# Kernel optimization log

Hardware: AMD Instinct MI355X
Metric: run time of the kernel (lower is better)

The kernel has to match this reference:

```python
"""Hybrid interleaved diffusion / flow-matching trunk over latent tokens with an un-noised context prefix.

Inputs:
  x      (BATCH, SEQ, D_MODEL)      noisy latent tokens, flattened grid (row = t // GRID_W, col = t % GRID_W)
  c      (BATCH, D_MODEL)           per-sample conditioning vector (timestep + pooled condition)
  ctx    (BATCH, CTX_LEN, D_MODEL)  context tokens (no grid, no position)
  c_ctx  (D_MODEL,)                 learned modulation vector used for context tokens instead of c
  plus per-layer weights.
Output: (BATCH, SEQ, D_MODEL) latent stream after DEPTH layers and a final RMSNorm.
Layer i uses token mixer i mod 4: 0 bidirectional RG-LRU, 1 windowed GQA with sink logits,
2 two-dimensional neighbourhood attention, 3 bidirectional S5 diagonal state space.
Every mixer branch carries a SiLU gate path (Mamba-style widening); each layer is one
adaLN-modulated pre-norm sub-layer with a gated residual add.
"""
import math
import jax
import jax.numpy as jnp
from jax import lax


D_MODEL = 1024
BATCH = 8
SEQ = 2048
DEPTH = 4

GRID_W = 64
CTX_LEN = 256
N_MIXERS = 4
EPS = 1e-6
NEG_INF = -1e30
ROPE_BASE = 10000.0
HEAD_DIM = 64

LRU_WIDTH = 1408
LRU_BLOCKS = 16
LRU_BW = LRU_WIDTH // LRU_BLOCKS
CONV_W = 4
LRU_C = 8.0

SWA_HEADS = 16
SWA_KV_HEADS = 4
WINDOW = 128
BLOCK_Q = 128

NA_HEADS = 16
NA_ROWS = 8
NA_COLS = 16

S5_WIDTH = 1024
S5_GROUP = 16
S5_GROUPS = S5_WIDTH // S5_GROUP
S5_STATE = 64


def rmsnorm(x, g):
    xf = x.astype(jnp.float32)
    y = xf * lax.rsqrt(jnp.mean(xf * xf, axis=-1, keepdims=True) + EPS)
    return (y * g.astype(jnp.float32)).astype(x.dtype)


def modulation(vec, w, b):
    m = jax.nn.silu(vec) @ w + b
    shift, scale, gate = jnp.split(m, 3, axis=-1)
    return shift[:, None, :], scale[:, None, :], gate[:, None, :]


def axial_rope(t_len):
    pos = jnp.arange(t_len)
    row = (pos // GRID_W).astype(jnp.float32)
    col = (pos % GRID_W).astype(jnp.float32)
    n_ax = HEAD_DIM // 4
    freqs = ROPE_BASE ** (-jnp.arange(n_ax, dtype=jnp.float32) / n_ax)
    ang = jnp.concatenate([row[:, None] * freqs, col[:, None] * freqs], axis=-1)
    return jnp.cos(ang), jnp.sin(ang)


def apply_rope(x, cos, sin):
    shape = (1, x.shape[1]) + (1,) * (x.ndim - 3) + (cos.shape[-1],)
    cos = cos.reshape(shape)
    sin = sin.reshape(shape)
    x1, x2 = jnp.split(x.astype(jnp.float32), 2, axis=-1)
    return jnp.concatenate([x1 * cos - x2 * sin, x2 * cos + x1 * sin], axis=-1).astype(x.dtype)


def sink_softmax(s, sink):
    s = s.astype(jnp.float32)
    sk = jnp.broadcast_to(sink.astype(jnp.float32), s.shape[:-1] + (1,))
    return jax.nn.softmax(jnp.concatenate([sk, s], axis=-1), axis=-1)[..., 1:]


def linear_scan(a, b, h0=None):
    def combine(l, r):
        return l[0] * r[0], r[0] * l[1] + r[1]
    a_cum, h = lax.associative_scan(combine, (a, b), axis=1)
    if h0 is not None:
        h = h + a_cum * h0[:, None]
    return h


def scan_with_prefix(a_c, b_c, a_l, b_l, reverse):
    if reverse:
        a_c, b_c, a_l, b_l = [jnp.flip(t, axis=1) for t in (a_c, b_c, a_l, b_l)]
    h_c = linear_scan(a_c, b_c)
    h_l = linear_scan(a_l, b_l, h_c[:, -1])
    if reverse:
        h_c, h_l = jnp.flip(h_c, axis=1), jnp.flip(h_l, axis=1)
    return h_c, h_l


def centred_dwconv(u, w, b):
    pad_l = CONV_W // 2
    y = lax.conv_general_dilated(u, w[:, None, :], window_strides=(1,), padding=[(pad_l, CONV_W - 1 - pad_l)],
                                 dimension_numbers=('NWC', 'WIO', 'NWC'), feature_group_count=u.shape[-1])
    return y + b


def lru_coeffs(u, wa, ba, wx, bx, lam):
    bsz, t_len, _ = u.shape
    uf = u.astype(jnp.float32)
    ub = uf.reshape(bsz, t_len, LRU_BLOCKS, LRU_BW)
    r = jax.nn.sigmoid(jnp.einsum('btki,kij->btkj', ub, wa.astype(jnp.float32)).reshape(bsz, t_len, LRU_WIDTH)
                       + ba.astype(jnp.float32))
    i = jax.nn.sigmoid(jnp.einsum('btki,kij->btkj', ub, wx.astype(jnp.float32)).reshape(bsz, t_len, LRU_WIDTH)
                       + bx.astype(jnp.float32))
    log_a = -LRU_C * r * jax.nn.softplus(-lam.astype(jnp.float32))
    a = jnp.exp(log_a)
    b = jnp.sqrt(-jnp.expm1(2.0 * log_a)) * (i * uf)
    return a, b


def rglru_mixer(n_c, n_l, w_in, conv_w, conv_b, wa, ba, wx, bx, lam, w_out, ctx_out):
    if ctx_out:
        u_c, g_c = jnp.split(n_c @ w_in, 2, axis=-1)
    else:
        u_c = n_c @ w_in[:, :LRU_WIDTH]
    u_l, g_l = jnp.split(n_l @ w_in, 2, axis=-1)
    u_c = centred_dwconv(u_c, conv_w, conv_b)
    u_l = centred_dwconv(u_l, conv_w, conv_b)
    hc_dirs, hl_dirs = [], []
    for d in range(2):
        a_c, b_c = lru_coeffs(u_c, wa[d], ba[d], wx[d], bx[d], lam[d])
        a_l, b_l = lru_coeffs(u_l, wa[d], ba[d], wx[d], bx[d], lam[d])
        h_c, h_l = scan_with_prefix(a_c, b_c, a_l, b_l, reverse=(d == 1))
        hc_dirs.append(h_c)
        hl_dirs.append(h_l)
    h_l = hl_dirs[0] + hl_dirs[1]
    y_l = (h_l * jax.nn.silu(g_l.astype(jnp.float32))).astype(n_l.dtype) @ w_out
    y_c = None
    if ctx_out:
        h_c = hc_dirs[0] + hc_dirs[1]
        y_c = (h_c * jax.nn.silu(g_c.astype(jnp.float32))).astype(n_c.dtype) @ w_out
    return y_c, y_l


def swa_mixer(n_c, n_l, w_in, sink, w_out, ctx_out):
    bsz, t_len, _ = n_l.shape
    c_len = n_c.shape[1]
    qd = SWA_HEADS * HEAD_DIM
    kvd = SWA_KV_HEADS * HEAD_DIM
    grp = SWA_HEADS // SWA_KV_HEADS
    scale = HEAD_DIM ** -0.5
    sink_kg = sink.reshape(SWA_KV_HEADS, grp)[:, :, None, None]
    q, k, v, g = jnp.split(n_l @ w_in, [qd, qd + kvd, qd + 2 * kvd], axis=-1)
    q = (q * scale).reshape(bsz, t_len, SWA_KV_HEADS, grp, HEAD_DIM)
    k = k.reshape(bsz, t_len, SWA_KV_HEADS, HEAD_DIM)
    v = v.reshape(bsz, t_len, SWA_KV_HEADS, HEAD_DIM)
    if ctx_out:
        q_c, k_c, v_c, g_c = jnp.split(n_c @ w_in, [qd, qd + kvd, qd + 2 * kvd], axis=-1)
    else:
        k_c, v_c = jnp.split(n_c @ w_in[:, qd:qd + 2 * kvd], 2, axis=-1)
    k_c = k_c.reshape(bsz, c_len, SWA_KV_HEADS, HEAD_DIM)
    v_c = v_c.reshape(bsz, c_len, SWA_KV_HEADS, HEAD_DIM)
    cos, sin = axial_rope(t_len)
    q_rot = apply_rope(q, cos, sin)
    k_rot = apply_rope(k, cos, sin)
    nb = t_len // BLOCK_Q
    qb_rot = q_rot.reshape(bsz, nb, BLOCK_Q, SWA_KV_HEADS, grp, HEAD_DIM)
    qb = q.reshape(bsz, nb, BLOCK_Q, SWA_KV_HEADS, grp, HEAD_DIM)
    pad = ((0, 0), (BLOCK_Q, BLOCK_Q), (0, 0), (0, 0))
    kp = jnp.pad(k_rot, pad).reshape(bsz, nb + 2, BLOCK_Q, SWA_KV_HEADS, HEAD_DIM)
    vp = jnp.pad(v, pad).reshape(bsz, nb + 2, BLOCK_Q, SWA_KV_HEADS, HEAD_DIM)
    kb = jnp.concatenate([kp[:, :-2], kp[:, 1:-1], kp[:, 2:]], axis=2)
    vb = jnp.concatenate([vp[:, :-2], vp[:, 1:-1], vp[:, 2:]], axis=2)
    s_band = jnp.einsum('bnqkgd,bnskd->bnkgqs', qb_rot, kb).astype(jnp.float32)
    blk = jnp.arange(nb)[:, None]
    qpos = blk * BLOCK_Q + jnp.arange(BLOCK_Q)[None, :]
    kpos = (blk - 1) * BLOCK_Q + jnp.arange(3 * BLOCK_Q)[None, :]
    valid = ((jnp.abs(qpos[:, :, None] - kpos[:, None, :]) <= WINDOW)
             & (kpos[:, None, :] >= 0) & (kpos[:, None, :] < t_len))
    s_band = jnp.where(valid[None, :, None, None], s_band, NEG_INF)
    s_ctx = jnp.einsum('bnqkgd,bckd->bnkgqc', qb, k_c).astype(jnp.float32)
    p = sink_softmax(jnp.concatenate([s_ctx, s_band], axis=-1), sink_kg).astype(v.dtype)
    o = (jnp.einsum('bnkgqc,bckd->bnqkgd', p[..., :c_len], v_c)
         + jnp.einsum('bnkgqs,bnskd->bnqkgd', p[..., c_len:], vb)).reshape(bsz, t_len, qd)
    y_l = (o * jax.nn.silu(g)) @ w_out
    y_c = None
    if ctx_out:
        q_c = (q_c * scale).reshape(bsz, c_len, SWA_KV_HEADS, grp, HEAD_DIM)
        pc = sink_softmax(jnp.einsum('bckgd,bskd->bkgcs', q_c, k_c), sink_kg).astype(v_c.dtype)
        o_c = jnp.einsum('bkgcs,bskd->bckgd', pc, v_c).reshape(bsz, c_len, qd)
        y_c = (o_c * jax.nn.silu(g_c)) @ w_out
    return y_c, y_l


def na_mixer(n_c, n_l, w_in, rpb, w_out, ctx_out):
    bsz, t_len, _ = n_l.shape
    c_len = n_c.shape[1]
    rows = t_len // GRID_W
    kr = min(NA_ROWS, rows)
    wd = NA_HEADS * HEAD_DIM
    scale = HEAD_DIM ** -0.5
    q, k, v, g = jnp.split(n_l @ w_in, 4, axis=-1)
    if ctx_out:
        q_c, k_c, v_c, g_c = jnp.split(n_c @ w_in, 4, axis=-1)
    else:
        k_c, v_c = jnp.split(n_c @ w_in[:, wd:3 * wd], 2, axis=-1)
    k_c = k_c.reshape(bsz, c_len, NA_HEADS, HEAD_DIM)
    v_c = v_c.reshape(bsz, c_len, NA_HEADS, HEAD_DIM)
    qg = (q * scale).reshape(bsz, rows, GRID_W, NA_HEADS, HEAD_DIM)
    kg = k.reshape(bsz, rows, GRID_W, NA_HEADS, HEAD_DIM)
    vg = v.reshape(bsz, rows, GRID_W, NA_HEADS, HEAD_DIM)
    r = jnp.arange(rows)
    ridx = jnp.clip(r - kr // 2, 0, rows - kr)[:, None] + jnp.arange(kr)[None, :]
    kb = kg[:, ridx].reshape(bsz, rows, kr * GRID_W, NA_HEADS, HEAD_DIM)
    vb = vg[:, ridx].reshape(bsz, rows, kr * GRID_W, NA_HEADS, HEAD_DIM)
    s_nb = jnp.einsum('brqhd,brkhd->brhqk', qg, kb).astype(jnp.float32)
    cq = jnp.arange(GRID_W)
    cstart = jnp.clip(cq - NA_COLS // 2, 0, GRID_W - NA_COLS)
    col_ok = (cq[None, :] >= cstart[:, None]) & (cq[None, :] < cstart[:, None] + NA_COLS)
    dy = ridx - r[:, None]
    dxi = jnp.clip(cq[None, :] - cq[:, None] + NA_COLS - 1, 0, 2 * NA_COLS - 2)
    bias = rpb[:, dy[:, None, :, None] + NA_ROWS - 1, dxi[None, :, None, :]]
    bias = jnp.moveaxis(bias, 0, 1).reshape(rows, NA_HEADS, GRID_W, kr * GRID_W).astype(jnp.float32)
    mask = jnp.broadcast_to(col_ok[:, None, :], (GRID_W, kr, GRID_W)).reshape(GRID_W, kr * GRID_W)
    s_nb = jnp.where(mask, s_nb + bias, NEG_INF)
    s_ctx = jnp.einsum('brqhd,bchd->brhqc', qg, k_c).astype(jnp.float32)
    p = jax.nn.softmax(jnp.concatenate([s_ctx, s_nb], axis=-1), axis=-1).astype(v.dtype)
    o = (jnp.einsum('brhqc,bchd->brqhd', p[..., :c_len], v_c)
         + jnp.einsum('brhqk,brkhd->brqhd', p[..., c_len:], vb)).reshape(bsz, t_len, wd)
    y_l = (o * jax.nn.silu(g)) @ w_out
    y_c = None
    if ctx_out:
        q_c = (q_c * scale).reshape(bsz, c_len, NA_HEADS, HEAD_DIM)
        pc = jax.nn.softmax(jnp.einsum('bchd,bshd->bhcs', q_c, k_c).astype(jnp.float32), axis=-1).astype(v_c.dtype)
        o_c = jnp.einsum('bhcs,bshd->bchd', pc, v_c).reshape(bsz, c_len, wd)
        y_c = (o_c * jax.nn.silu(g_c)) @ w_out
    return y_c, y_l


def s5_readout(y, g, glu_w, glu_b, w_out, dtype):
    y = jax.nn.gelu(y)
    y = y * jax.nn.sigmoid(y @ glu_w.astype(jnp.float32) + glu_b.astype(jnp.float32))
    return (y * jax.nn.silu(g.astype(jnp.float32))).astype(dtype) @ w_out


def s5_mixer(n_c, n_l, w_in, a_re, a_im, log_dt, b_re, b_im, c_re, c_im, d_skip, glu_w, glu_b, w_out, ctx_out):
    bsz, t_len, _ = n_l.shape
    c_len = n_c.shape[1]
    f32 = jnp.float32
    u_l, g_l = jnp.split(n_l @ w_in, 2, axis=-1)
    if ctx_out:
        u_c, g_c = jnp.split(n_c @ w_in, 2, axis=-1)
    else:
        u_c = n_c @ w_in[:, :S5_WIDTH]

    def groups(u):
        return u.astype(f32).reshape(u.shape[0], u.shape[1], S5_GROUPS, S5_GROUP).astype(jnp.complex64)

    uc_g, ul_g = groups(u_c), groups(u_l)
    y_l = d_skip.astype(f32) * u_l.astype(f32)
    y_c = d_skip.astype(f32) * u_c.astype(f32)
    for d in range(2):
        lam = lax.complex(a_re[d].astype(f32), a_im[d].astype(f32))
        dt = jnp.exp(log_dt[d].astype(f32))[:, None]
        lam_bar = jnp.exp(lam * dt)
        b_bar = ((lam_bar - 1.0) / lam)[..., None] * lax.complex(b_re[d].astype(f32), b_im[d].astype(f32))
        c_mat = lax.complex(c_re[d].astype(f32), c_im[d].astype(f32))
        bu_c = jnp.einsum('btgi,gpi->btgp', uc_g, b_bar)
        bu_l = jnp.einsum('btgi,gpi->btgp', ul_g, b_bar)
        a_c = jnp.broadcast_to(lam_bar, (1, c_len, S5_GROUPS, S5_STATE))
        a_l = jnp.broadcast_to(lam_bar, (1, t_len, S5_GROUPS, S5_STATE))
        h_c, h_l = scan_with_prefix(a_c, bu_c, a_l, bu_l, reverse=(d == 1))
        y_l = y_l + jnp.einsum('btgp,gip->btgi', h_l, c_mat).real.reshape(bsz, t_len, S5_WIDTH)
        if ctx_out:
            y_c = y_c + jnp.einsum('btgp,gip->btgi', h_c, c_mat).real.reshape(bsz, c_len, S5_WIDTH)
    out_l = s5_readout(y_l, g_l, glu_w, glu_b, w_out, n_l.dtype)
    out_c = s5_readout(y_c, g_c, glu_w, glu_b, w_out, n_c.dtype) if ctx_out else None
    return out_c, out_l


def setup_inputs(seed: int = 0) -> dict:
    key = jax.random.key(seed)
    keys = iter(jax.random.split(key, 64))
    f32 = jnp.float32
    D = D_MODEL

    def nrm(shape, scale):
        return scale * jax.random.normal(next(keys), shape, f32)

    def gain(n):
        return 1.0 + nrm((n,), 0.05)

    qd = SWA_HEADS * HEAD_DIM
    kvd = SWA_KV_HEADS * HEAD_DIM
    wd = NA_HEADS * HEAD_DIM
    inp = {}
    inp['x'] = nrm((BATCH, SEQ, D), 1.0)
    inp['c'] = nrm((BATCH, D), 1.0)
    inp['ctx'] = nrm((BATCH, CTX_LEN, D), 1.0)
    inp['c_ctx'] = nrm((D,), 1.0)
    inp['ada_w0'] = nrm((D, 3 * D), 0.5 * D ** -0.5)
    inp['ada_b0'] = nrm((3 * D,), 0.02)
    inp['norm0'] = gain(D)
    inp['w_in0'] = nrm((D, 2 * LRU_WIDTH), D ** -0.5)
    inp['conv_w0'] = nrm((CONV_W, LRU_WIDTH), CONV_W ** -0.5)
    inp['conv_b0'] = nrm((LRU_WIDTH,), 0.02)
    inp['lru_wa0'] = nrm((2, LRU_BLOCKS, LRU_BW, LRU_BW), LRU_BW ** -0.5)
    inp['lru_ba0'] = nrm((2, LRU_WIDTH), 0.02)
    inp['lru_wx0'] = nrm((2, LRU_BLOCKS, LRU_BW, LRU_BW), LRU_BW ** -0.5)
    inp['lru_bx0'] = nrm((2, LRU_WIDTH), 0.02)
    a0 = jax.random.uniform(next(keys), (2, LRU_WIDTH), f32, 0.9 ** (1.0 / LRU_C), 0.999 ** (1.0 / LRU_C))
    inp['lru_lam0'] = jnp.log(a0) - jnp.log1p(-a0)
    inp['w_out0'] = nrm((LRU_WIDTH, D), LRU_WIDTH ** -0.5)
    inp['ada_w1'] = nrm((D, 3 * D), 0.5 * D ** -0.5)
    inp['ada_b1'] = nrm((3 * D,), 0.02)
    inp['norm1'] = gain(D)
    inp['w_in1'] = nrm((D, 2 * qd + 2 * kvd), D ** -0.5)
    inp['sink1'] = nrm((SWA_HEADS,), 1.0)
    inp['w_out1'] = nrm((qd, D), qd ** -0.5)
    inp['ada_w2'] = nrm((D, 3 * D), 0.5 * D ** -0.5)
    inp['ada_b2'] = nrm((3 * D,), 0.02)
    inp['norm2'] = gain(D)
    inp['w_in2'] = nrm((D, 4 * wd), D ** -0.5)
    inp['rpb2'] = nrm((NA_HEADS, 2 * NA_ROWS - 1, 2 * NA_COLS - 1), 0.1)
    inp['w_out2'] = nrm((wd, D), wd ** -0.5)
    inp['ada_w3'] = nrm((D, 3 * D), 0.5 * D ** -0.5)
    inp['ada_b3'] = nrm((3 * D,), 0.02)
    inp['norm3'] = gain(D)
    inp['w_in3'] = nrm((D, 2 * S5_WIDTH), D ** -0.5)
    inp['s5_a_re3'] = -0.5 + nrm((2, S5_GROUPS, S5_STATE), 0.01)
    inp['s5_a_im3'] = math.pi * jnp.arange(S5_STATE, dtype=f32) + nrm((2, S5_GROUPS, S5_STATE), 0.01)
    inp['s5_log_dt3'] = jax.random.uniform(next(keys), (2, S5_GROUPS), f32, math.log(1e-3), math.log(1e-1))
    inp['s5_b_re3'] = nrm((2, S5_GROUPS, S5_STATE, S5_GROUP), (2 * S5_GROUP) ** -0.5)
    inp['s5_b_im3'] = nrm((2, S5_GROUPS, S5_STATE, S5_GROUP), (2 * S5_GROUP) ** -0.5)
    inp['s5_c_re3'] = nrm((2, S5_GROUPS, S5_GROUP, S5_STATE), (2 * S5_STATE) ** -0.5)
    inp['s5_c_im3'] = nrm((2, S5_GROUPS, S5_GROUP, S5_STATE), (2 * S5_STATE) ** -0.5)
    inp['s5_d3'] = nrm((S5_WIDTH,), 1.0)
    inp['glu_w3'] = nrm((S5_WIDTH, S5_WIDTH), S5_WIDTH ** -0.5)
    inp['glu_b3'] = nrm((S5_WIDTH,), 0.02)
    inp['w_out3'] = nrm((S5_WIDTH, D), S5_WIDTH ** -0.5)
    inp['norm_f'] = gain(D)
    return inp


def reference(x, c, ctx, c_ctx,
              ada_w0, ada_b0, norm0, w_in0, conv_w0, conv_b0, lru_wa0, lru_ba0, lru_wx0, lru_bx0, lru_lam0, w_out0,
              ada_w1, ada_b1, norm1, w_in1, sink1, w_out1,
              ada_w2, ada_b2, norm2, w_in2, rpb2, w_out2,
              ada_w3, ada_b3, norm3, w_in3, s5_a_re3, s5_a_im3, s5_log_dt3, s5_b_re3, s5_b_im3, s5_c_re3, s5_c_im3,
              s5_d3, glu_w3, glu_b3, w_out3,
              norm_f):
    mixers = (rglru_mixer, swa_mixer, na_mixer, s5_mixer)
    layers = (
        ((ada_w0, ada_b0, norm0), (w_in0, conv_w0, conv_b0, lru_wa0, lru_ba0, lru_wx0, lru_bx0, lru_lam0, w_out0)),
        ((ada_w1, ada_b1, norm1), (w_in1, sink1, w_out1)),
        ((ada_w2, ada_b2, norm2), (w_in2, rpb2, w_out2)),
        ((ada_w3, ada_b3, norm3), (w_in3, s5_a_re3, s5_a_im3, s5_log_dt3, s5_b_re3, s5_b_im3, s5_c_re3, s5_c_im3,
                                   s5_d3, glu_w3, glu_b3, w_out3)),
    )
    h_lat, h_ctx = x, ctx
    for i in range(DEPTH):
        (ada_w, ada_b, g_norm), margs = layers[i]
        ctx_out = i < DEPTH - 1
        sh_l, sc_l, gt_l = modulation(c, ada_w, ada_b)
        sh_c, sc_c, gt_c = modulation(c_ctx[None, :], ada_w, ada_b)
        n_l = rmsnorm(h_lat, g_norm) * (1.0 + sc_l) + sh_l
        n_c = rmsnorm(h_ctx, g_norm) * (1.0 + sc_c) + sh_c
        y_c, y_l = mixers[i % N_MIXERS](n_c, n_l, *margs, ctx_out=ctx_out)
        h_lat = h_lat + gt_l * y_l
        if ctx_out:
            h_ctx = h_ctx + gt_c * y_c
    return rmsnorm(h_lat, norm_f)
```

## Files before the change

kernel.hip:

```cpp
#include <hip/hip_runtime.h>
#include <hip/hip_cooperative_groups.h>
#include <cstdio>
namespace cg = cooperative_groups;

#define DI __device__ __forceinline__
typedef unsigned short bf16_t;
typedef short bf16x8 __attribute__((ext_vector_type(8)));
typedef short s16x4 __attribute__((ext_vector_type(4)));
typedef float f32x16 __attribute__((ext_vector_type(16)));
typedef float f32x4 __attribute__((ext_vector_type(4)));
typedef unsigned u32x2 __attribute__((ext_vector_type(2)));
typedef unsigned u32x4 __attribute__((ext_vector_type(4)));

#define MFMA32(a, b, c) __builtin_amdgcn_mfma_f32_32x32x16_bf16((a), (b), (c), 0, 0, 0)
#define MFMA16(a, b, c) __builtin_amdgcn_mfma_f32_16x16x32_bf16((a), (b), (c), 0, 0, 0)

constexpr int D = 1024, NB = 8, SEQ = 2048, CTXL = 256;
constexpr int RL = NB * SEQ;
constexpr int RC = NB * CTXL;
constexpr int R = RL + RC;
constexpr int LW = 1408;
constexpr int NCH = R / 16;
constexpr int NCHP = 1280;

constexpr size_t O_WT_IN0 = 0;
constexpr size_t O_WT_OUT0 = O_WT_IN0 + (size_t)2816 * 1024 * 2;
constexpr size_t O_WT_IN1 = O_WT_OUT0 + (size_t)1024 * 2816 * 2;
constexpr size_t O_WT_OUT1 = O_WT_IN1 + (size_t)2560 * 1024 * 2;
constexpr size_t O_WT_IN2 = O_WT_OUT1 + (size_t)1024 * 1024 * 2;
constexpr size_t O_WT_OUT2 = O_WT_IN2 + (size_t)4096 * 1024 * 2;
constexpr size_t O_WT_IN3 = O_WT_OUT2 + (size_t)1024 * 1024 * 2;
constexpr size_t O_WT_GLU = O_WT_IN3 + (size_t)2048 * 1024 * 2;
constexpr size_t O_WT_OUT3 = O_WT_GLU + (size_t)1024 * 1024 * 2;
constexpr size_t O_WG = O_WT_OUT3 + (size_t)1024 * 1024 * 2;
constexpr size_t O_MOD = O_WG + (size_t)16 * 2 * 192 * 96 * 2;
constexpr size_t O_ROPEC = O_MOD + (size_t)4 * 9 * 3072 * 4;
constexpr size_t O_ROPES = O_ROPEC + (size_t)2048 * 32 * 4;
constexpr size_t O_POW = O_ROPES + (size_t)2048 * 32 * 4;
constexpr size_t O_BBAR = O_POW + (size_t)2 * 64 * 17 * 64 * 8;
constexpr size_t O_HCTX = O_BBAR + (size_t)2 * 64 * 64 * 16 * 8;
constexpr size_t O_BAR = O_HCTX + (size_t)RC * 1024 * 4;
constexpr size_t O_DYN = O_BAR + 16384;
constexpr size_t O_U0 = O_DYN;
constexpr size_t O_G0 = O_U0 + (size_t)R * LW * 2;
constexpr size_t O_ACT0 = O_G0 + (size_t)R * LW * 2;
constexpr size_t O_NBUF0 = O_ACT0;
constexpr size_t O_NBUF = O_DYN;
constexpr size_t O_Q1 = O_NBUF + (size_t)R * 1024 * 2;
constexpr size_t O_QR1 = O_Q1 + (size_t)R * 1024 * 2;
constexpr size_t O_K1 = O_QR1 + (size_t)RL * 1024 * 2;
constexpr size_t O_VTL1 = O_K1 + (size_t)R * 256 * 2;
constexpr size_t O_VTC1 = O_VTL1 + (size_t)8 * 4 * 64 * 2048 * 2;
constexpr size_t O_G1 = O_VTC1 + (size_t)8 * 4 * 64 * 256 * 2;
constexpr size_t O_ACT1 = O_G1 + (size_t)R * 1024 * 2;
constexpr size_t O_Q2 = O_NBUF + (size_t)R * 1024 * 2;
constexpr size_t O_K2 = O_Q2 + (size_t)R * 1024 * 2;
constexpr size_t O_VTL2 = O_K2 + (size_t)R * 1024 * 2;
constexpr size_t O_VTC2 = O_VTL2 + (size_t)8 * 16 * 64 * 2048 * 2;
constexpr size_t O_G2 = O_VTC2 + (size_t)8 * 16 * 64 * 256 * 2;
constexpr size_t O_ACT2 = O_NBUF;
constexpr size_t O_SLOC = O_DYN;
constexpr size_t O_YG = O_DYN;
constexpr size_t O_ACT3 = O_YG + (size_t)RL * 1024 * 2;
constexpr size_t O_ACAT = O_DYN + (size_t)64 * NCHP * 256 * 4;
constexpr size_t O_G3 = O_ACAT + (size_t)64 * NCH * 512 * 2;
constexpr size_t O_GT = O_WT_IN2;
constexpr size_t O_MYT = O_WT_IN0;
static_assert(O_WT_OUT1 - O_WT_IN0 == (size_t)64 * 256 * 512 * 2 && O_WT_OUT2 - O_WT_IN2 == (size_t)64 * 256 * 256 * 2, "S5 matrix aliases");
constexpr size_t WS_END = O_ACT0 + (size_t)R * LW * 2 * 2;
static_assert(O_G3 + (size_t)RL * 1024 * 2 <= WS_END && O_ACT1 + (size_t)R * 1024 * 2 <= WS_END && O_G2 + (size_t)R * 1024 * 2 <= WS_END, "workspace map");
static_assert(WS_END <= (size_t)256 * 1024 * 1024, "workspace budget");

struct Params {
  const float* in[44];
  float* out;
  char* ws;
};

typedef __bf16 bf16n2 __attribute__((ext_vector_type(2)));
DI bf16_t f2bf(float x) { const __bf16 b = (__bf16)x; return __builtin_bit_cast(unsigned short, b); }
DI float bf2f(bf16_t b) { return __uint_as_float(((unsigned)b) << 16); }
DI unsigned pack2(float lo, float hi) { bf16n2 v; v[0] = (__bf16)lo; v[1] = (__bf16)hi; return __builtin_bit_cast(unsigned, v); }
DI float bflo(unsigned u) { return __uint_as_float(u << 16); }
DI float bfhi(unsigned u) { return __uint_as_float(u & 0xffff0000u); }
DI float frcp(float x) { return __builtin_amdgcn_rcpf(x); }
DI float sigm(float x) { return frcp(1.f + __expf(-x)); }
DI float silu(float x) { return x * frcp(1.f + __expf(-x)); }
DI float gelu_tanh(float x) {
  float z = 0.7978845608028654f * (x + 0.044715f * x * x * x);
  float e = __expf(2.f * z);
  float t = 1.f - 2.f * frcp(e + 1.f);
  return 0.5f * x * (1.f + t);
}
DI int opaque_tid() { int t = threadIdx.x; asm volatile("" : "+v"(t)); return t; }
DI int crow(int i, int h) { return (i & 3) + 8 * (i >> 2) + 4 * h; }
DI f32x16 zero16() { f32x16 z; _Pragma("unroll") for (int i = 0; i < 16; ++i) z[i] = 0.f; return z; }
DI void sincos_rev(float rev, float& s, float& c) { rev = rev - rintf(rev); s = __builtin_amdgcn_sinf(rev); c = __builtin_amdgcn_cosf(rev); }

#define LAS __attribute__((address_space(3)))
namespace pg8 {
constexpr int BM = 256, BK = 64, HALF = 128, HTB = HALF * BK * 2, STAGE_BYTES = 8 * HTB;
DI int lds_byte(int r, int c) { const int st = (r >> 4) * 2 + (c >> 5), rr = r & 15, cc = c & 31, ob = rr * 64 + cc * 2; return st * 1024 + (ob ^ (((ob >> 9) & 1) << 5)); }
DI void stage_rc(int b, int& R_, int& C_) { const int st = b / 1024, sb = b % 1024, swz = sb ^ (((sb >> 9) & 1) << 5); R_ = (st >> 1) * 16 + swz / 64; C_ = (st & 1) * 32 + (swz % 64) / 2; }
DI int perm32(int rho) { const int n = rho >> 4, i = rho & 15; return 8 * (i >> 2) + 4 * n + (i & 3); }
struct Unit { int pm, pn, pb; };
struct Gemm { const bf16_t* A; const bf16_t* Bt; int lda, ldb, K, nM, nN, nB; int strideA, strideB; int rot; };
DI bool next_unit(const Gemm& g, int i, Unit& u) {
  const int G = gridDim.x, per = g.nM * g.nN, nwg = per * g.nB;
  const int c = (blockIdx.x + g.rot) % G;
  const long L = (long)i * G + c;
  if (L >= nwg) return false;
  int wgid = (int)L;
  { const int q = nwg / 8, r = nwg % 8, xcd = wgid % 8, off = wgid / 8; wgid = (xcd < r ? xcd * (q + 1) : r * (q + 1) + (xcd - r) * q) + off; }
  const int pb = wgid / per, w = wgid - pb * per;
  const int nig = 8 * g.nN, gid = w / nig, fm = gid * 8, gsz = (g.nM - fm) < 8 ? (g.nM - fm) : 8;
  u.pb = pb; u.pm = fm + ((w % nig) % gsz); u.pn = (w % nig) / gsz;
  return true;
}

template <class Epi>
DI void gemm_phase(LAS unsigned char* lds, const Gemm g, const Epi& E) {
  const int tid = opaque_tid(), wid = __builtin_amdgcn_readfirstlane(tid >> 6), lane = tid & 63, wr = wid >> 2, wc = wid & 3, fr = lane & 15, fq = lane >> 4;
  const int K = g.K, nt = K / BK;
  unsigned voffA[2], voffB[2];
#pragma unroll
  for (int i = 0; i < 2; ++i) { int R_, C_; stage_rc(tid * 16 + i * 8192, R_, C_); const int Rb = Epi::PERM ? ((R_ & ~31) + perm32(R_ & 31)) : R_;
    voffA[i] = (unsigned)(R_ * g.lda + C_) * 2u; voffB[i] = (unsigned)(Rb * g.ldb + C_) * 2u; }
  const size_t kstep = (size_t)(BK * 2);
  const size_t hstepA = (size_t)HALF * g.lda * 2, hstepB = (size_t)HALF * g.ldb * 2;
  const size_t tstepA = 2 * hstepA, tstepB = 2 * hstepB;
  const unsigned ldsw = (unsigned)wid * 1024u;
  const int aoff = lds_byte(wr * 64 + fr, fq * 8), boff = lds_byte(wc * 32 + fr, fq * 8);
#define PG8_SA(b, h) (((b) * 2 + (h)) * HTB)
#define PG8_SB(b, h) ((4 + (b) * 2 + (h)) * HTB)
#define PG8_STAGE(bufoff, gbase, voff) do { _Pragma("unroll") for (int _i = 0; _i < 2; ++_i) \
        __builtin_amdgcn_global_load_lds((const unsigned*)((const char*)(gbase) + (voff)[_i]), (LAS unsigned*)(lds + (bufoff) + ldsw + _i * 8192), 16, 0, 0); } while (0)
#define PG8_LDA(dst, b, h) do { _Pragma("unroll") for (int m = 0; m < 4; ++m) _Pragma("unroll") for (int k = 0; k < 2; ++k) dst[m][k] = *(const LAS bf16x8*)(lds + PG8_SA(b, h) + aoff + m * 2048 + k * 1024); } while (0)
#define PG8_LDB(dst, b, h) do { _Pragma("unroll") for (int n = 0; n < 2; ++n) _Pragma("unroll") for (int k = 0; k < 2; ++k) dst[n][k] = *(const LAS bf16x8*)(lds + PG8_SB(b, h) + boff + n * 2048 + k * 1024); } while (0)
#define PG8_MMA(ai, bj, At, Bt) do { __builtin_amdgcn_s_setprio(1); _Pragma("unroll") for (int m = 0; m < 4; ++m) _Pragma("unroll") for (int n = 0; n < 2; ++n) _Pragma("unroll") for (int k = 0; k < 2; ++k) \
        acc[ai][bj][m][n] = __builtin_amdgcn_mfma_f32_16x16x32_bf16(Bt[n][k], At[m][k], acc[ai][bj][m][n], 0, 0, 0); __builtin_amdgcn_s_setprio(0); } while (0)
#define PG8_WAIT_V(n) asm volatile("s_waitcnt vmcnt(" #n ")" ::: "memory")
#define PG8_WAIT_L(n) asm volatile("s_waitcnt lgkmcnt(" #n ")" ::: "memory")
#define PG8_BAR __builtin_amdgcn_s_barrier()
#define PG8_SCHED __builtin_amdgcn_sched_barrier(0)
  Unit cur, nxt; int ui = 0;
  if (!next_unit(g, 0, cur)) return;
  f32x4 acc[2][2][4][2];
#pragma unroll
  for (int a = 0; a < 2; ++a)
#pragma unroll
    for (int b = 0; b < 2; ++b)
#pragma unroll
      for (int m = 0; m < 4; ++m)
#pragma unroll
        for (int n = 0; n < 2; ++n) acc[a][b][m][n] = (f32x4){0.f, 0.f, 0.f, 0.f};
  bf16x8 At[4][2], B0[2][2], B1[2][2];
  const char* cA = (const char*)(g.A + (size_t)cur.pb * g.strideA) + (size_t)cur.pm * tstepA;
  const char* cB = (const char*)(g.Bt + (size_t)cur.pb * g.strideB) + (size_t)cur.pn * tstepB;
  PG8_STAGE(PG8_SB(0, 0), cB, voffB); PG8_STAGE(PG8_SA(0, 0), cA, voffA); PG8_STAGE(PG8_SB(0, 1), cB + hstepB, voffB); PG8_STAGE(PG8_SA(0, 1), cA + hstepA, voffA);
  if (wr == 1) PG8_BAR;
  PG8_WAIT_V(4); PG8_BAR;
  PG8_STAGE(PG8_SB(1, 0), cB + kstep, voffB); PG8_STAGE(PG8_SA(1, 0), cA + kstep, voffA); PG8_STAGE(PG8_SB(1, 1), cB + hstepB + kstep, voffB);
  PG8_WAIT_V(6); PG8_BAR;
  for (;;) {
    const bool has_next = next_unit(g, ui + 1, nxt);
    const char* nA = has_next ? (const char*)(g.A + (size_t)nxt.pb * g.strideA) + (size_t)nxt.pm * tstepA : cA;
    const char* nB = has_next ? (const char*)(g.Bt + (size_t)nxt.pb * g.strideB) + (size_t)nxt.pn * tstepB : cB;
    for (int t = 0; t < nt; t += 2) {
      const bool last = (t == nt - 2);
      const char* a1 = cA + (size_t)(t + 1) * kstep;
      const char* a2 = last ? nA : cA + (size_t)(t + 2) * kstep; const char* b2 = last ? nB : cB + (size_t)(t + 2) * kstep;
      const char* a3 = a2 + kstep; const char* b3 = b2 + kstep;
      PG8_LDB(B0, 0, 0); PG8_SCHED; PG8_LDA(At, 0, 0); PG8_STAGE(PG8_SA(1, 1), a1 + hstepA, voffA);
      PG8_WAIT_L(8); PG8_BAR; PG8_WAIT_L(0); PG8_MMA(0, 0, At, B0); PG8_BAR; PG8_SCHED;
      PG8_LDB(B1, 0, 1); PG8_STAGE(PG8_SB(0, 0), b2, voffB);
      PG8_BAR; PG8_WAIT_L(0); PG8_MMA(0, 1, At, B1); PG8_BAR;
      PG8_LDA(At, 0, 1); PG8_STAGE(PG8_SA(0, 0), a2, voffA);
      PG8_BAR; PG8_WAIT_L(0); PG8_MMA(1, 0, At, B0); PG8_BAR; PG8_SCHED;
      PG8_STAGE(PG8_SB(0, 1), b2 + hstepB, voffB);
      PG8_WAIT_V(6); PG8_BAR; PG8_MMA(1, 1, At, B1); PG8_BAR;
      PG8_LDB(B0, 1, 0); PG8_SCHED; PG8_LDA(At, 1, 0); PG8_STAGE(PG8_SA(0, 1), a2 + hstepA, voffA);
      PG8_WAIT_L(8); PG8_BAR; PG8_WAIT_L(0); PG8_MMA(0, 0, At, B0); PG8_BAR; PG8_SCHED;
      PG8_LDB(B1, 1, 1); PG8_STAGE(PG8_SB(1, 0), b3, voffB);
      PG8_BAR; PG8_WAIT_L(0); PG8_MMA(0, 1, At, B1); PG8_BAR;
      PG8_LDA(At, 1, 1); PG8_STAGE(PG8_SA(1, 0), a3, voffA);
      PG8_BAR; PG8_WAIT_L(0); PG8_MMA(1, 0, At, B0); PG8_BAR; PG8_SCHED;
      PG8_STAGE(PG8_SB(1, 1), b3 + hstepB, voffB);
      PG8_WAIT_V(6); PG8_BAR; PG8_MMA(1, 1, At, B1); PG8_BAR;
    }
    E(acc, cur, wr, wc, fr, fq);
    if (!has_next) break;
#pragma unroll
    for (int a = 0; a < 2; ++a)
#pragma unroll
      for (int b = 0; b < 2; ++b)
#pragma unroll
        for (int m = 0; m < 4; ++m)
#pragma unroll
          for (int n = 0; n < 2; ++n) acc[a][b][m][n] = (f32x4){0.f, 0.f, 0.f, 0.f};
    cur = nxt; cA = nA; cB = nB; ++ui;
  }
  PG8_WAIT_V(0);
  if (wr == 0) PG8_BAR;
  PG8_BAR;
#undef PG8_SA
#undef PG8_SB
#undef PG8_STAGE
#undef PG8_LDA
#undef PG8_LDB
#undef PG8_MMA
#undef PG8_WAIT_V
#undef PG8_WAIT_L
#undef PG8_BAR
#undef PG8_SCHED
}
}
using pg8::Unit;
typedef f32x4 AccT[2][2][4][2];

DI void asm_fence() { asm volatile("" ::: "memory"); }
#define EPI_ROWS _Pragma("unroll") for (int ai = 0; ai < 2; ++ai) _Pragma("unroll") for (int m = 0; m < 4; ++m) if ((asm_fence(), true))
DI u32x4 pack8f(const f32x4& a, const f32x4& b) { u32x4 w; w[0] = pack2(a[0], a[1]); w[1] = pack2(a[2], a[3]); w[2] = pack2(b[0], b[1]); w[3] = pack2(b[2], b[3]); return w; }
DI size_t k_off(int t, int d) { return (size_t)(t >> 5) * 2048 + (((d >> 4) * 64 + ((d >> 3) & 1) * 32 + (t & 31)) << 3) + (d & 7); }

struct EpiL0In {
  static constexpr bool PERM = true;
  bf16_t* U0; bf16_t* G0;
  DI void operator()(const AccT& acc, const Unit& u, int wr, int wc, int fr, int fq) const {
    EPI_ROWS { const int row = u.pm * 256 + ai * 128 + wr * 64 + m * 16 + fr;
      _Pragma("unroll") for (int bj = 0; bj < 2; ++bj) { const int c0 = u.pn * 256 + bj * 128 + wc * 32 + 8 * fq;
        bf16_t* dst = c0 < LW ? U0 + (size_t)row * LW + c0 : G0 + (size_t)row * LW + (c0 - LW);
        *(u32x4*)dst = pack8f(acc[ai][bj][m][0], acc[ai][bj][m][1]); } }
  }
};

struct EpiOut {
  static constexpr bool PERM = false;
  const float* in_lat; const float* in_ctx; float* out_lat; float* out_ctx; const float* gate;
  DI void operator()(const AccT& acc, const Unit& u, int wr, int wc, int fr, int fq) const {
    const int rb = u.pm * 256;
    const float* src; float* dst; const float* g; int rr;
    if (rb < RL) { src = in_lat; dst = out_lat; rr = rb; g = gate + (size_t)(rb >> 11) * 3072; }
    else { src = in_ctx; dst = out_ctx; rr = rb - RL; g = gate + (size_t)8 * 3072; }
    EPI_ROWS { const int row = rr + ai * 128 + wr * 64 + m * 16 + fr;
      _Pragma("unroll") for (int bj = 0; bj < 2; ++bj) _Pragma("unroll") for (int n = 0; n < 2; ++n) {
        const int c = u.pn * 256 + bj * 128 + wc * 32 + 16 * n + 4 * fq;
        const f32x4 hv = *(const f32x4*)(src + (size_t)row * 1024 + c), gv = *(const f32x4*)(g + c);
        *(f32x4*)(dst + (size_t)row * 1024 + c) = hv + gv * acc[ai][bj][m][n]; } }
  }
};

struct EpiL1 {
  static constexpr bool PERM = true;
  bf16_t *Q, *QR, *Kb, *G; const float *rc, *rs;
  DI void operator()(const AccT& acc, const Unit& u, int wr, int wc, int fr, int fq) const {
    const int rb = u.pm * 256; const bool lat = rb < RL;
    EPI_ROWS { const int row = rb + ai * 128 + wr * 64 + m * 16 + fr;
      _Pragma("unroll") for (int bj = 0; bj < 2; ++bj) { const int c0 = u.pn * 256 + bj * 128 + wc * 32 + 8 * fq;
        const f32x4 v0 = acc[ai][bj][m][0], v1 = acc[ai][bj][m][1];
        if (c0 < 1280) {
          const int d0 = (c0 & 63) >> 1;
          float x1[4] = {v0[0], v0[2], v1[0], v1[2]}, x2[4] = {v0[1], v0[3], v1[1], v1[3]};
          float y1[4], y2[4];
          int t = 0;
          if (lat) {
            t = row & 2047;
            const f32x4 c4 = *(const f32x4*)(rc + t * 32 + d0), s4 = *(const f32x4*)(rs + t * 32 + d0);
            _Pragma("unroll") for (int j = 0; j < 4; ++j) { y1[j] = x1[j] * c4[j] - x2[j] * s4[j]; y2[j] = x2[j] * c4[j] + x1[j] * s4[j]; }
          } else { t = (row - RL) & 255; _Pragma("unroll") for (int j = 0; j < 4; ++j) { y1[j] = x1[j]; y2[j] = x2[j]; } }
          if (c0 < 1024) {
            const size_t o = (size_t)row * 1024 + (c0 & ~63) + d0;
            u32x2 a, b2; a[0] = pack2(x1[0] * 0.125f, x1[1] * 0.125f); a[1] = pack2(x1[2] * 0.125f, x1[3] * 0.125f);
            b2[0] = pack2(x2[0] * 0.125f, x2[1] * 0.125f); b2[1] = pack2(x2[2] * 0.125f, x2[3] * 0.125f);
            *(u32x2*)(Q + o) = a; *(u32x2*)(Q + o + 32) = b2;
            if (lat) {
              a[0] = pack2(y1[0] * 0.125f, y1[1] * 0.125f); a[1] = pack2(y1[2] * 0.125f, y1[3] * 0.125f);
              b2[0] = pack2(y2[0] * 0.125f, y2[1] * 0.125f); b2[1] = pack2(y2[2] * 0.125f, y2[3] * 0.125f);
              *(u32x2*)(QR + o) = a; *(u32x2*)(QR + o + 32) = b2;
            }
          } else {
            const int kvh = (c0 - 1024) >> 6;
            bf16_t* kh = lat ? Kb + (size_t)((row >> 11) * 4 + kvh) * 64 * 2048 : Kb + (size_t)RL * 256 + (size_t)(((row - RL) >> 8) * 4 + kvh) * 8 * 2048;
            u32x2 a, b2; a[0] = pack2(y1[0], y1[1]); a[1] = pack2(y1[2], y1[3]); b2[0] = pack2(y2[0], y2[1]); b2[1] = pack2(y2[2], y2[3]);
            *(u32x2*)(kh + k_off(t, d0)) = a; *(u32x2*)(kh + k_off(t, d0 + 32)) = b2;
          }
        } else {
          *(u32x4*)(G + (size_t)row * 1024 + (c0 - 1280)) = pack8f(v0, v1);
        } } }
  }
};

template <int H>
struct EpiV {
  static constexpr bool PERM = true;
  bf16_t *VtL, *VtC;
  DI void operator()(const AccT& acc, const Unit& u, int wr, int wc, int fr, int fq) const {
    const bool latn = u.pn * 256 < RL;
    bf16_t* basep = latn ? VtL : VtC;
    const int tsh = latn ? 11 : 8, tiles = latn ? 64 : 8;
    const int nb = (latn ? u.pn * 256 : u.pn * 256 - RL) + wc * 32 + 8 * fq;
    EPI_ROWS { const int rowd = u.pm * 256 + ai * 128 + wr * 64 + m * 16 + fr, head = rowd >> 6, d = rowd & 63;
      const unsigned rowoff = (unsigned)(((d >> 5) * 128 + (d & 31)) << 3);
      _Pragma("unroll") for (int bj = 0; bj < 2; ++bj) { const int nn = nb + bj * 128;
        const int bidx = nn >> tsh, t = nn & ((1 << tsh) - 1);
        const unsigned off = (unsigned)(((bidx * H + head) * tiles + (t >> 5)) * 2048) + rowoff + (unsigned)((((t & 31) >> 4) * 64) << 3) + (unsigned)(((t >> 3) & 1) * 4);
        const f32x4 v0 = acc[ai][bj][m][0], v1 = acc[ai][bj][m][1];
        u32x2 a, b2; a[0] = pack2(v0[0], v0[1]); a[1] = pack2(v0[2], v0[3]); b2[0] = pack2(v1[0], v1[1]); b2[1] = pack2(v1[2], v1[3]);
        *(u32x2*)(basep + off) = a; *(u32x2*)(basep + off + 256) = b2; } }
  }
};

struct EpiL2 {
  static constexpr bool PERM = true;
  bf16_t *Q, *Kb, *G;
  DI void operator()(const AccT& acc, const Unit& u, int wr, int wc, int fr, int fq) const {
    const int rb = u.pm * 256; const bool lat = rb < RL;
    EPI_ROWS { const int row = rb + ai * 128 + wr * 64 + m * 16 + fr;
      _Pragma("unroll") for (int bj = 0; bj < 2; ++bj) { const int c0 = u.pn * 256 + bj * 128 + wc * 32 + 8 * fq;
        const f32x4 v0 = acc[ai][bj][m][0], v1 = acc[ai][bj][m][1];
        if (c0 < 1024) *(u32x4*)(Q + (size_t)row * 1024 + c0) = pack8f(v0 * 0.125f, v1 * 0.125f);
        else if (c0 < 2048) {
          const int hd = (c0 - 1024) >> 6, d0 = c0 & 63;
          bf16_t* kh; int t;
          if (lat) { kh = Kb + (size_t)((row >> 11) * 16 + hd) * 64 * 2048; t = row & 2047; }
          else { const int rr = row - RL; kh = Kb + (size_t)RL * 1024 + (size_t)((rr >> 8) * 16 + hd) * 8 * 2048; t = rr & 255; }
          *(u32x4*)(kh + k_off(t, d0)) = pack8f(v0, v1);
        } else *(u32x4*)(G + (size_t)row * 1024 + (c0 - 2048)) = pack8f(v0, v1); } }
  }
};

struct EpiL3In {
  static constexpr bool PERM = true;
  bf16_t *ACAT, *G;
  DI void operator()(const AccT& acc, const Unit& u, int wr, int wc, int fr, int fq) const {
    EPI_ROWS { const int row = u.pm * 256 + ai * 128 + wr * 64 + m * 16 + fr;
      _Pragma("unroll") for (int bj = 0; bj < 2; ++bj) { const int c0 = u.pn * 256 + bj * 128 + wc * 32 + 8 * fq;
        const u32x4 w = pack8f(acc[ai][bj][m][0], acc[ai][bj][m][1]);
        if (c0 < 1024) *(u32x4*)(ACAT + ((size_t)(c0 >> 4) * NCH + (row >> 4)) * 512 + (row & 15) * 16 + (c0 & 15)) = w;
        else if (row < RL) *(u32x4*)(G + (size_t)row * 1024 + (c0 - 1024)) = w; } }
  }
};

struct EpiS5State {
  static constexpr bool PERM = false;
  float* S;
  DI void operator()(const AccT& acc, const Unit& u, int wr, int wc, int fr, int fq) const {
    float* sp = S + ((size_t)u.pb * NCHP + u.pm * 256) * 256 + wc * 32 + 4 * fq;
    EPI_ROWS { const unsigned o = (unsigned)(ai * 128 + wr * 64 + m * 16 + fr) * 256u;
      *(f32x4*)(sp + o) = acc[ai][0][m][0]; *(f32x4*)(sp + o + 16) = acc[ai][0][m][1];
      *(f32x4*)(sp + o + 128) = acc[ai][1][m][0]; *(f32x4*)(sp + o + 144) = acc[ai][1][m][1]; }
  }
};

struct EpiS5Y {
  static constexpr bool PERM = true;
  bf16_t* YG;
  DI void operator()(const AccT& acc, const Unit& u, int wr, int wc, int fr, int fq) const {
    EPI_ROWS { const int chunk = u.pm * 256 + ai * 128 + wr * 64 + m * 16 + fr;
      _Pragma("unroll") for (int bj = 0; bj < 2; ++bj) { const int n0 = bj * 128 + wc * 32 + 8 * fq;
        f32x4 v0 = acc[ai][bj][m][0], v1 = acc[ai][bj][m][1];
        _Pragma("unroll") for (int j = 0; j < 4; ++j) { v0[j] = gelu_tanh(v0[j]); v1[j] = gelu_tanh(v1[j]); }
        *(u32x4*)(YG + ((size_t)chunk * 16 + (n0 >> 4)) * 1024 + u.pb * 16 + (n0 & 15)) = pack8f(v0, v1); } }
  }
};

struct EpiGlu {
  static constexpr bool PERM = true;
  const bf16_t *YG, *G; const float* gb; bf16_t* ACT;
  DI void operator()(const AccT& acc, const Unit& u, int wr, int wc, int fr, int fq) const {
    EPI_ROWS { const int row = u.pm * 256 + ai * 128 + wr * 64 + m * 16 + fr;
      _Pragma("unroll") for (int bj = 0; bj < 2; ++bj) { const int c0 = u.pn * 256 + bj * 128 + wc * 32 + 8 * fq;
        const size_t idx = (size_t)row * 1024 + c0;
        const u32x4 y = *(const u32x4*)(YG + idx), gg = *(const u32x4*)(G + idx);
        const f32x4 b0 = *(const f32x4*)(gb + c0), b1 = *(const f32x4*)(gb + c0 + 4);
        const f32x4 v0 = acc[ai][bj][m][0], v1 = acc[ai][bj][m][1];
        u32x4 w;
        w[0] = pack2(bflo(y[0]) * sigm(v0[0] + b0[0]) * silu(bflo(gg[0])), bfhi(y[0]) * sigm(v0[1] + b0[1]) * silu(bfhi(gg[0])));
        w[1] = pack2(bflo(y[1]) * sigm(v0[2] + b0[2]) * silu(bflo(gg[1])), bfhi(y[1]) * sigm(v0[3] + b0[3]) * silu(bfhi(gg[1])));
        w[2] = pack2(bflo(y[2]) * sigm(v1[0] + b1[0]) * silu(bflo(gg[2])), bfhi(y[2]) * sigm(v1[1] + b1[1]) * silu(bfhi(gg[2])));
        w[3] = pack2(bflo(y[3]) * sigm(v1[2] + b1[2]) * silu(bflo(gg[3])), bfhi(y[3]) * sigm(v1[3] + b1[3]) * silu(bfhi(gg[3])));
        *(u32x4*)(ACT + idx) = w; } }
  }
};

struct TrJob { const float* W; bf16_t* dst; int N, ldd, k0, n0, perm, dup; };
DI TrJob tr_job(const Params& p, int j) {
  constexpr int T0 = 16 * 44, T1 = T0 + 22 * 16, T2 = T1 + 16 * 40, T3 = T2 + 256, T4 = T3 + 16 * 64, T5 = T4 + 256, T6 = T5 + 16 * 32, T7 = T6 + 256;
  char* ws = p.ws;
  TrJob t; int tile, K; t.perm = 0; t.dup = 0;
  bf16_t* base;
  if (j < T0) { t.W = p.in[7]; K = 1024; t.N = 2816; base = (bf16_t*)(ws + O_WT_IN0); tile = j; }
  else if (j < T1) { t.W = p.in[15]; K = 1408; t.N = 1024; base = (bf16_t*)(ws + O_WT_OUT0); tile = j - T0; }
  else if (j < T2) { t.W = p.in[19]; K = 1024; t.N = 2560; base = (bf16_t*)(ws + O_WT_IN1); tile = j - T1; }
  else if (j < T3) { t.W = p.in[21]; K = 1024; t.N = 1024; base = (bf16_t*)(ws + O_WT_OUT1); tile = j - T2; }
  else if (j < T4) { t.W = p.in[25]; K = 1024; t.N = 4096; base = (bf16_t*)(ws + O_WT_IN2); tile = j - T3; }
  else if (j < T5) { t.W = p.in[27]; K = 1024; t.N = 1024; base = (bf16_t*)(ws + O_WT_OUT2); tile = j - T4; }
  else if (j < T6) { t.W = p.in[31]; K = 1024; t.N = 2048; base = (bf16_t*)(ws + O_WT_IN3); tile = j - T5; }
  else if (j < T7) { t.W = p.in[40]; K = 1024; t.N = 1024; base = (bf16_t*)(ws + O_WT_GLU); tile = j - T6; }
  else { t.W = p.in[42]; K = 1024; t.N = 1024; base = (bf16_t*)(ws + O_WT_OUT3); tile = j - T7; }
  const int tn = t.N >> 6, tk_i = tile / tn;
  t.k0 = tk_i * 64; t.n0 = (tile - tk_i * tn) * 64;
  t.ldd = K;
  int drow = t.n0;
  if (j >= T0 && j < T1) { t.ldd = 2816; t.dup = 1; }
  else if (j >= T1 && j < T2) {
    if (t.n0 < 1280) t.perm = 1;
    else if (t.n0 < 1536) drow = 2304 + (t.n0 - 1280);
    else drow = t.n0 - 256;
  } else if (j >= T3 && j < T4) {
    if (t.n0 >= 3072) drow = t.n0 - 1024;
    else if (t.n0 >= 2048) drow = 3072 + (t.n0 - 2048);
  }
  t.dst = base + (size_t)drow * t.ldd + t.k0;
  return t;
}

DI void phase0(const Params& p, char* smem) {
  char* ws = p.ws;
  float* smf = (float*)smem;
  const int NT_ = blockDim.x;
  for (int job = blockIdx.x; job < 384; job += gridDim.x) {
    const int l = job / 96, n0 = (job % 96) * 32;
    const float* aw = l == 0 ? p.in[4] : l == 1 ? p.in[16] : l == 2 ? p.in[22] : p.in[28];
    const float* ab = l == 0 ? p.in[5] : l == 1 ? p.in[17] : l == 2 ? p.in[23] : p.in[29];
    float* sv = smf;
    float* red = smf + 9 * 1024;
    for (int idx = threadIdx.x; idx < 9 * 1024; idx += NT_) {
      const int v = idx >> 10, k = idx & 1023;
      const float x = v < 8 ? p.in[1][v * 1024 + k] : p.in[3][k];
      sv[idx] = silu(x);
    }
    __syncthreads();
    const int col = threadIdx.x & 31, ks = threadIdx.x >> 5;
    float a[9];
    _Pragma("unroll") for (int v = 0; v < 9; ++v) a[v] = 0.f;
    for (int kb = ks * 64; kb < ks * 64 + 64; kb += 16) {
      float wv[16];
      _Pragma("unroll") for (int u = 0; u < 16; ++u) wv[u] = aw[(size_t)(kb + u) * 3072 + n0 + col];
      _Pragma("unroll") for (int u = 0; u < 16; ++u) _Pragma("unroll") for (int v = 0; v < 9; ++v) a[v] += sv[v * 1024 + kb + u] * wv[u];
    }
    _Pragma("unroll") for (int v = 0; v < 9; ++v) red[(ks * 9 + v) * 32 + col] = a[v];
    __syncthreads();
    float* MOD = (float*)(ws + O_MOD);
    for (int idx = threadIdx.x; idx < 9 * 32; idx += NT_) {
      const int v = idx >> 5, cc = idx & 31;
      float sum = ab[n0 + cc];
      _Pragma("unroll") for (int q = 0; q < 16; ++q) sum += red[(q * 9 + v) * 32 + cc];
      MOD[(size_t)(l * 9 + v) * 3072 + n0 + cc] = sum;
    }
    __syncthreads();
  }
  {
    constexpr int NTL = 16 * 44 + 22 * 16 + 16 * 40 + 256 + 16 * 64 + 256 + 16 * 32 + 256 + 256;
    const int G = gridDim.x;
    const int c = threadIdx.x & 63, rr = threadIdx.x >> 6, kp = threadIdx.x & 31, nb = threadIdx.x >> 5;
    int j = (blockIdx.x + G - (384 % G)) % G;
    float v[8];
    TrJob cur{};
    if (j < NTL) { cur = tr_job(p, j); _Pragma("unroll") for (int i = 0; i < 8; ++i) v[i] = cur.W[(size_t)(cur.k0 + i * 8 + rr) * cur.N + cur.n0 + c]; }
    for (; j < NTL; j += G) {
      _Pragma("unroll") for (int i = 0; i < 8; ++i) smf[(i * 8 + rr) * 65 + c] = v[i];
      const TrJob me = cur;
      if (j + G < NTL) { cur = tr_job(p, j + G); _Pragma("unroll") for (int i = 0; i < 8; ++i) v[i] = cur.W[(size_t)(cur.k0 + i * 8 + rr) * cur.N + cur.n0 + c]; }
      __syncthreads();
      _Pragma("unroll") for (int i = 0; i < 4; ++i) {
        const int n = nb + 16 * i;
        const int dr = me.perm ? (((n & 31) << 1) | (n >> 5)) : n;
        const unsigned w = pack2(smf[(2 * kp) * 65 + n], smf[(2 * kp + 1) * 65 + n]);
        bf16_t* d = me.dst + (size_t)dr * me.ldd + 2 * kp;
        *(unsigned*)d = w;
        if (me.dup) *(unsigned*)(d + 1408) = w;
      }
      __syncthreads();
    }
  }
  const int gt = blockIdx.x * blockDim.x + threadIdx.x, gn = gridDim.x * blockDim.x;
  {
    bf16_t* WG = (bf16_t*)(ws + O_WG);
    for (int idx = gt; idx < 16 * 2 * 192 * 96; idx += gn) {
      const int kk = idx % 96; int t = idx / 96; const int n = t % 192; t /= 192; const int d = t & 1, k = t >> 1;
      const int c = n >> 5, gate = (n >> 4) & 1, ch = c * 16 + (n & 15);
      float v = 0.f;
      if (ch < 88 && kk < 88) { const float* w = gate ? p.in[12] : p.in[10]; v = w[((size_t)(d * 16 + k) * 88 + kk) * 88 + ch]; }
      WG[idx] = f2bf(v);
    }
  }
  {
    float* RCt = (float*)(ws + O_ROPEC); float* RSt = (float*)(ws + O_ROPES);
    for (int idx = gt; idx < 2048 * 32; idx += gn) {
      const int t = idx >> 5, j = idx & 31;
      const float pos = (float)(j < 16 ? (t >> 6) : (t & 63));
      const float freq = exp2f(-(float)(j & 15) * (13.287712379549449f / 16.f));
      float s, c; sincos_rev(pos * freq * 0.15915494309189535f, s, c);
      RCt[idx] = c; RSt[idx] = s;
    }
  }
  {
    float2* POW = (float2*)(ws + O_POW); float2* BB = (float2*)(ws + O_BBAR);
    for (int idx = gt; idx < 2 * 64 * 17 * 64; idx += gn) {
      const int pp = idx & 63; int t = idx >> 6; const int n = t % 17; t /= 17;
      const float are = p.in[32][t * 64 + pp], aim = p.in[33][t * 64 + pp], dt = expf(p.in[34][t]);
      const float mag = expf((float)n * are * dt);
      const double rev = (double)n * (double)aim * (double)dt * 0.15915494309189535;
      float s, c; sincos_rev((float)(rev - rint(rev)), s, c);
      POW[idx] = make_float2(mag * c, mag * s);
    }
    for (int idx = gt; idx < 2 * 64 * 64 * 16; idx += gn) {
      const int t = idx >> 4;
      const int dg = t >> 6;
      const float are = p.in[32][t], aim = p.in[33][t], dt = expf(p.in[34][dg]);
      const float mag = expf(are * dt);
      const double rev = (double)aim * (double)dt * 0.15915494309189535;
      float s, c; sincos_rev((float)(rev - rint(rev)), s, c);
      const float nr = mag * c - 1.f, ni = mag * s;
      const float den = 1.f / (are * are + aim * aim);
      const float cr = (nr * are + ni * aim) * den, ci = (ni * are - nr * aim) * den;
      const float br = p.in[35][idx], bi = p.in[36][idx];
      BB[idx] = make_float2(cr * br - ci * bi, cr * bi + ci * br);
    }
  }
}

DI void norm_phase(const float* lat, const float* ctx, const float* gn, const float* mod  , bf16_t* NB_) {
  const int tid_ = opaque_tid();
  const int lane = tid_ & 63;
  const int w0 = blockIdx.x * 8 + (tid_ >> 6), nw = gridDim.x * 8;
  for (int row = w0; row < R; row += nw) {
    const float* src; const float* m;
    if (row < RL) { src = lat + (size_t)row * 1024; m = mod + (size_t)(row >> 11) * 3072; }
    else { src = ctx + (size_t)(row - RL) * 1024; m = mod + (size_t)8 * 3072; }
    f32x4 v[4]; float ss = 0.f;
    _Pragma("unroll") for (int i = 0; i < 4; ++i) { v[i] = *(const f32x4*)(src + (i * 64 + lane) * 4); ss += v[i][0] * v[i][0] + v[i][1] * v[i][1] + v[i][2] * v[i][2] + v[i][3] * v[i][3]; }
    _Pragma("unroll") for (int o = 32; o >= 1; o >>= 1) ss += __shfl_xor(ss, o);
    const float rstd = rsqrtf(ss * (1.f / 1024.f) + 1e-6f);
    _Pragma("unroll") for (int i = 0; i < 4; ++i) {
      const int k = (i * 64 + lane) * 4;
      const f32x4 g = *(const f32x4*)(gn + k), sh = *(const f32x4*)(m + k), sc = *(const f32x4*)(m + 1024 + k);
      u32x2 o;
      o[0] = pack2(v[i][0] * rstd * g[0] * (1.f + sc[0]) + sh[0], v[i][1] * rstd * g[1] * (1.f + sc[1]) + sh[1]);
      o[1] = pack2(v[i][2] * rstd * g[2] * (1.f + sc[2]) + sh[2], v[i][3] * rstd * g[3] * (1.f + sc[3]) + sh[3]);
      *(u32x2*)(NB_ + (size_t)row * 1024 + k) = o;
    }
  }
}

DI void final_norm_phase(float* H, const float* gn) {
  const int tid_ = opaque_tid();
  const int lane = tid_ & 63;
  const int w0 = blockIdx.x * 8 + (tid_ >> 6), nw = gridDim.x * 8;
  for (int row = w0; row < RL; row += nw) {
    float* src = H + (size_t)row * 1024;
    f32x4 v[4]; float ss = 0.f;
    _Pragma("unroll") for (int i = 0; i < 4; ++i) { v[i] = *(const f32x4*)(src + (i * 64 + lane) * 4); ss += v[i][0] * v[i][0] + v[i][1] * v[i][1] + v[i][2] * v[i][2] + v[i][3] * v[i][3]; }
    _Pragma("unroll") for (int o = 32; o >= 1; o >>= 1) ss += __shfl_xor(ss, o);
    const float rstd = rsqrtf(ss * (1.f / 1024.f) + 1e-6f);
    _Pragma("unroll") for (int i = 0; i < 4; ++i) {
      const int k = (i * 64 + lane) * 4;
      const f32x4 g = *(const f32x4*)(gn + k);
      f32x4 o; o[0] = v[i][0] * rstd * g[0]; o[1] = v[i][1] * rstd * g[1]; o[2] = v[i][2] * rstd * g[2]; o[3] = v[i][3] * rstd * g[3];
      *(f32x4*)(src + k) = o;
    }
  }
}

DI void lru_phase(const Params& p, char* smem) {
  char* ws = p.ws;
  const int tid_ = opaque_tid();
  const int sub = tid_ >> 8;
  smem += sub * 36864;
  bf16_t* Wl = (bf16_t*)smem;
  bf16_t* Uc = Wl + 96 * 96;
  float* aggA = (float*)(Uc + 64 * 96);
  float* aggH = aggA + 16 * 48;
  const bf16_t* U0 = (const bf16_t*)(ws + O_U0);
  const bf16_t* G0 = (const bf16_t*)(ws + O_G0);
  const int tid = tid_ & 255, lane = tid & 63, w = tid >> 6, col = lane & 15, quad = lane >> 4;
  for (int item = blockIdx.x * 2 + sub; item < 512; item += gridDim.x * 2) {
    const int half = item & 1, dir = (item >> 1) & 1, k = (item >> 2) & 15, b = item >> 6;
    bf16_t* ACT = (bf16_t*)(ws + O_ACT0) + dir * LW;
    __syncthreads();
    {
      const u32x4* src = (const u32x4*)((const bf16_t*)(ws + O_WG) + ((size_t)(k * 2 + dir) * 192 + half * 96) * 96);
      u32x4* dst = (u32x4*)Wl;
      for (int i = tid; i < 96 * 96 / 8; i += 256) dst[i] = src[i];
      if (tid < 64) { u32x4 z; z[0] = z[1] = z[2] = z[3] = 0u; *(u32x4*)(Uc + tid * 96 + 88) = z; }
    }
    float ba[3], bx[3], sp8[3];
    _Pragma("unroll") for (int c = 0; c < 3; ++c) {
      const int ch = 48 * half + 16 * c + col;
      if (ch < 88) {
        ba[c] = p.in[11][dir * LW + k * 88 + ch]; bx[c] = p.in[13][dir * LW + k * 88 + ch];
        sp8[c] = 8.f * log1pf(expf(-p.in[14][dir * LW + k * 88 + ch]));
      } else { ba[c] = 0.f; bx[c] = 0.f; sp8[c] = 0.f; }
    }
    const int cp = tid % 44, run = tid / 44;
    float cw[4][2], cb2[2];
    _Pragma("unroll") for (int t = 0; t < 4; ++t) { cw[t][0] = p.in[8][t * LW + k * 88 + 2 * cp]; cw[t][1] = p.in[8][t * LW + k * 88 + 2 * cp + 1]; }
    cb2[0] = p.in[9][k * 88 + 2 * cp]; cb2[1] = p.in[9][k * 88 + 2 * cp + 1];
    float carry = 0.f;
    unsigned un[19];
    auto tile_info = [&](int ti, int& rowbase, int& L, int& t0) {
      if (ti < 4) { rowbase = RL + b * 256; L = 256; t0 = (dir ? 3 - ti : ti) * 64; }
      else { rowbase = b * 2048; L = 2048; t0 = (dir ? 31 - (ti - 4) : (ti - 4)) * 64; }
    };
    auto prefetch = [&](int ti) {
      int rowbase, L, t0; tile_info(ti, rowbase, L, t0);
      _Pragma("unroll") for (int i = 0; i < 19; ++i) {
        const int tt = t0 + 16 * run - 2 + i;
        unsigned v = 0u;
        if (tid < 176 && tt >= 0 && tt < L) v = *(const unsigned*)(U0 + (size_t)(rowbase + tt) * LW + k * 88 + 2 * cp);
        un[i] = v;
      }
    };
    prefetch(0);
    for (int ti = 0; ti < 36; ++ti) {
      int rowbase, L, t0; tile_info(ti, rowbase, L, t0);
      if (tid < 176) {
        _Pragma("unroll") for (int t = 0; t < 16; ++t) {
          const float y0 = cb2[0] + cw[0][0] * bflo(un[t]) + cw[1][0] * bflo(un[t + 1]) + cw[2][0] * bflo(un[t + 2]) + cw[3][0] * bflo(un[t + 3]);
          const float y1 = cb2[1] + cw[0][1] * bfhi(un[t]) + cw[1][1] * bfhi(un[t + 1]) + cw[2][1] * bfhi(un[t + 2]) + cw[3][1] * bfhi(un[t + 3]);
          *(unsigned*)(Uc + (16 * run + t) * 96 + 2 * cp) = pack2(y0, y1);
        }
      }
      if (ti + 1 < 36) prefetch(ti + 1);
      bf16_t gv[3][4];
      _Pragma("unroll") for (int c = 0; c < 3; ++c) {
        const int ch = 48 * half + 16 * c + col;
        _Pragma("unroll") for (int j = 0; j < 4; ++j)
          gv[c][j] = ch < 88 ? G0[(size_t)(rowbase + t0 + 16 * w + 4 * quad + j) * LW + k * 88 + ch] : (bf16_t)0;
      }
      __syncthreads();
      bf16x8 af[3];
      _Pragma("unroll") for (int ks = 0; ks < 3; ++ks) af[ks] = *(const bf16x8*)(Uc + (16 * w + col) * 96 + ks * 32 + quad * 8);
      float hl[3][4], ac[3][4];
      _Pragma("unroll") for (int c = 0; c < 3; ++c) {
        f32x4 gA = {0.f, 0.f, 0.f, 0.f}, gX = {0.f, 0.f, 0.f, 0.f};
        _Pragma("unroll") for (int ks = 0; ks < 3; ++ks) {
          const bf16x8 bA = *(const bf16x8*)(Wl + ((c * 2 + 0) * 16 + col) * 96 + ks * 32 + quad * 8);
          const bf16x8 bX = *(const bf16x8*)(Wl + ((c * 2 + 1) * 16 + col) * 96 + ks * 32 + quad * 8);
          gA = MFMA16(af[ks], bA, gA);
          gX = MFMA16(af[ks], bX, gX);
        }
        float a[4], bb[4];
        _Pragma("unroll") for (int j = 0; j < 4; ++j) {
          const float uval = bf2f(Uc[(16 * w + 4 * quad + j) * 96 + 48 * half + 16 * c + col]);
          const float rg = sigm(gA[j] + ba[c]), ig = sigm(gX[j] + bx[c]);
          a[j] = __expf(-sp8[c] * rg);
          bb[j] = __builtin_amdgcn_sqrtf(fmaxf(1.f - a[j] * a[j], 0.f)) * ig * uval;
        }
        if (dir == 0) {
          hl[c][0] = bb[0]; ac[c][0] = a[0];
          _Pragma("unroll") for (int j = 1; j < 4; ++j) { hl[c][j] = a[j] * hl[c][j - 1] + bb[j]; ac[c][j] = a[j] * ac[c][j - 1]; }
          aggA[(4 * w + quad) * 48 + 16 * c + col] = ac[c][3]; aggH[(4 * w + quad) * 48 + 16 * c + col] = hl[c][3];
        } else {
          hl[c][3] = bb[3]; ac[c][3] = a[3];
          _Pragma("unroll") for (int j = 2; j >= 0; --j) { hl[c][j] = a[j] * hl[c][j + 1] + bb[j]; ac[c][j] = a[j] * ac[c][j + 1]; }
          aggA[(4 * w + quad) * 48 + 16 * c + col] = ac[c][0]; aggH[(4 * w + quad) * 48 + 16 * c + col] = hl[c][0];
        }
      }
      __syncthreads();
      if (tid < 48) {
        float A_[16], H_[16];
        _Pragma("unroll") for (int s_ = 0; s_ < 16; ++s_) { A_[s_] = aggA[s_ * 48 + tid]; H_[s_] = aggH[s_ * 48 + tid]; }
        float cin = carry;
        if (dir == 0) { _Pragma("unroll") for (int s_ = 0; s_ < 16; ++s_) { aggA[s_ * 48 + tid] = cin; cin = A_[s_] * cin + H_[s_]; } }
        else { _Pragma("unroll") for (int s_ = 15; s_ >= 0; --s_) { aggA[s_ * 48 + tid] = cin; cin = A_[s_] * cin + H_[s_]; } }
        carry = cin;
      }
      __syncthreads();
      _Pragma("unroll") for (int c = 0; c < 3; ++c) {
        const int ch = 48 * half + 16 * c + col;
        if (ch < 88) {
          const float cin = aggA[(4 * w + quad) * 48 + 16 * c + col];
          _Pragma("unroll") for (int j = 0; j < 4; ++j) {
            const size_t idx = (size_t)(rowbase + t0 + 16 * w + 4 * quad + j) * (2 * LW) + k * 88 + ch;
            const float hv = hl[c][j] + ac[c][j] * cin;
            ACT[idx] = f2bf(hv * silu(bf2f(gv[c][j])));
          }
        }
      }
    }
  }
}

struct AttnSt { f32x16 O0, O1; float m, l; };
DI bf16x8 ld16(const bf16_t* p) { return *(const bf16x8*)p; }
DI bf16x8 ld8x2(const bf16_t* p0) { const s16x4 a = *(const s16x4*)p0; const s16x4 b = *(const s16x4*)(p0 + 8); return __builtin_shufflevector(a, b, 0, 1, 2, 3, 4, 5, 6, 7); }
DI bf16x8 pack8(const f32x16& P, int s) {
  u32x4 u;
  _Pragma("unroll") for (int j = 0; j < 4; ++j) u[j] = pack2(P[8 * s + 2 * j], P[8 * s + 2 * j + 1]);
  return __builtin_bit_cast(bf16x8, u);
}

struct KVt { bf16x8 k0, k1, k2, k3, v00, v01, v10, v11; };
DI void attn_load(KVt& t, const bf16_t* kt_, const bf16_t* vt_) {
  t.k0 = ld16(kt_); t.k1 = ld16(kt_ + 512); t.k2 = ld16(kt_ + 1024); t.k3 = ld16(kt_ + 1536);
  t.v00 = ld16(vt_); t.v01 = ld16(vt_ + 512); t.v10 = ld16(vt_ + 1024); t.v11 = ld16(vt_ + 1536);
}
template <class F>
DI void attn_compute(AttnSt& st, const bf16x8 (&qf)[4], const KVt& t, F fmod) {
  f32x16 S = zero16();
  S = MFMA32(t.k0, qf[0], S); S = MFMA32(t.k1, qf[1], S); S = MFMA32(t.k2, qf[2], S); S = MFMA32(t.k3, qf[3], S);
  float mx = -3.0e38f;
  _Pragma("unroll") for (int i = 0; i < 16; ++i) { S[i] = fmod(i, S[i]); mx = fmaxf(mx, S[i]); }
  mx = fmaxf(mx, __shfl_xor(mx, 32));
  const float mn = fmaxf(st.m, mx);
  const float alpha = __expf(st.m - mn);
  st.m = mn;
  float ls = 0.f;
  f32x16 P;
  _Pragma("unroll") for (int i = 0; i < 16; ++i) { P[i] = __expf(S[i] - mn); ls += P[i]; }
  st.l = st.l * alpha + ls;
  _Pragma("unroll") for (int i = 0; i < 16; ++i) { st.O0[i] *= alpha; st.O1[i] *= alpha; }
  const bf16x8 p0 = pack8(P, 0), p1 = pack8(P, 1);
  st.O0 = MFMA32(t.v00, p0, st.O0); st.O0 = MFMA32(t.v01, p1, st.O0);
  st.O1 = MFMA32(t.v10, p0, st.O1); st.O1 = MFMA32(t.v11, p1, st.O1);
}

DI void attn_finish(AttnSt& st, const bf16_t* Grow  , bf16_t* Arow  , int h) {
  const float lt = st.l + __shfl_xor(st.l, 32);
  const float inv = frcp(lt);
  _Pragma("unroll") for (int q = 0; q < 4; ++q) {
    const int d0 = 8 * q + 4 * h;
    {
      const u32x2 g = *(const u32x2*)(Grow + d0);
      u32x2 o;
      o[0] = pack2(st.O0[4 * q + 0] * inv * silu(bflo(g[0])), st.O0[4 * q + 1] * inv * silu(bfhi(g[0])));
      o[1] = pack2(st.O0[4 * q + 2] * inv * silu(bflo(g[1])), st.O0[4 * q + 3] * inv * silu(bfhi(g[1])));
      *(u32x2*)(Arow + d0) = o;
    }
    {
      const u32x2 g = *(const u32x2*)(Grow + 32 + d0);
      u32x2 o;
      o[0] = pack2(st.O1[4 * q + 0] * inv * silu(bflo(g[0])), st.O1[4 * q + 1] * inv * silu(bfhi(g[0])));
      o[1] = pack2(st.O1[4 * q + 2] * inv * silu(bflo(g[1])), st.O1[4 * q + 3] * inv * silu(bfhi(g[1])));
      *(u32x2*)(Arow + 32 + d0) = o;
    }
  }
}

DI void swa_phase(const Params& p) {
  char* ws = p.ws;
  const bf16_t* Q = (const bf16_t*)(ws + O_Q1); const bf16_t* QR = (const bf16_t*)(ws + O_QR1); const bf16_t* Kb = (const bf16_t*)(ws + O_K1);
  const bf16_t* VtL = (const bf16_t*)(ws + O_VTL1); const bf16_t* VtC = (const bf16_t*)(ws + O_VTC1);
  const bf16_t* G = (const bf16_t*)(ws + O_G1); bf16_t* ACT = (bf16_t*)(ws + O_ACT1);
  const float* sink = p.in[20];
  const int tid_ = opaque_tid();
  const int lane = tid_ & 63, r = lane & 31, h = lane >> 5;
  const int vb_ = (gridDim.x % 8 == 0) ? (blockIdx.x & 7) * (gridDim.x >> 3) + (blockIdx.x >> 3) : blockIdx.x;
  const int wid = vb_ * 8 + (tid_ >> 6), nw = gridDim.x * 8;
  auto ident = [](int, float s) { return s; };
  for (int it = wid; it < 8192 + 1024; it += nw) {
    int b, kvh, g4, qt; const bool lat = it < 8192;
    if (lat) { g4 = it & 3; qt = (it >> 2) & 63; kvh = (it >> 8) & 3; b = it >> 10; }
    else { const int j = it - 8192; g4 = j & 3; qt = (j >> 2) & 7; kvh = (j >> 5) & 3; b = j >> 7; }
    const int head = kvh * 4 + g4;
    const size_t qrow = lat ? (size_t)b * 2048 + qt * 32 + r : (size_t)RL + b * 256 + qt * 32 + r;
    AttnSt st; st.O0 = zero16(); st.O1 = zero16(); st.m = sink[head]; st.l = h == 0 ? 1.f : 0.f;
    bf16x8 qf[4], qfr[4];
    _Pragma("unroll") for (int ks = 0; ks < 4; ++ks) qf[ks] = ld16(Q + qrow * 1024 + head * 64 + ks * 16 + 8 * h);
    if (lat) { _Pragma("unroll") for (int ks = 0; ks < 4; ++ks) qfr[ks] = ld16(QR + qrow * 1024 + head * 64 + ks * 16 + 8 * h); }
    else { _Pragma("unroll") for (int ks = 0; ks < 4; ++ks) qfr[ks] = qf[ks]; }
    const bf16_t* kc = Kb + (size_t)RL * 256 + (size_t)(b * 4 + kvh) * 8 * 2048 + lane * 8;
    const bf16_t* vc = VtC + (size_t)(b * 4 + kvh) * 8 * 2048 + lane * 8;
    const bf16_t* kl = Kb + (size_t)(b * 4 + kvh) * 64 * 2048 + lane * 8;
    const bf16_t* vl = VtL + (size_t)(b * 4 + kvh) * 64 * 2048 + lane * 8;
    const int kt_lo = max(qt - 4, 0), kt_hi = min(qt + 4, 63);
    const int nt = lat ? 8 + (kt_hi - kt_lo + 1) : 8;
    auto load_tile = [&](int j, KVt& t) {
      if (j < 8) attn_load(t, kc + (size_t)j * 2048, vc + (size_t)j * 2048);
      else { const int kt = kt_lo + j - 8; attn_load(t, kl + (size_t)kt * 2048, vl + (size_t)kt * 2048); }
    };
    KVt cur, nxt;
    load_tile(0, cur);
    for (int j = 0; j < 8; ++j) {
      nxt = cur;
      if (j + 1 < nt) load_tile(j + 1, nxt);
      attn_compute(st, qf, cur, ident);
      cur = nxt;
    }
    for (int j = 8; j < nt; ++j) {
      nxt = cur;
      if (j + 1 < nt) load_tile(j + 1, nxt);
      const int dq = qt * 32 + r - (kt_lo + j - 8) * 32;
      attn_compute(st, qfr, cur, [&](int i, float s) { const int d = dq - crow(i, h); return (d <= 128 && d >= -128) ? s : -1.0e30f; });
      cur = nxt;
    }
    attn_finish(st, G + qrow * 1024 + head * 64, ACT + qrow * 1024 + head * 64, h);
  }
}

DI void na_phase(const Params& p, char* smem) {
  char* ws = p.ws;
  const bf16_t* Q = (const bf16_t*)(ws + O_Q2); const bf16_t* Kb = (const bf16_t*)(ws + O_K2);
  const bf16_t* VtL = (const bf16_t*)(ws + O_VTL2); const bf16_t* VtC = (const bf16_t*)(ws + O_VTC2);
  const bf16_t* G = (const bf16_t*)(ws + O_G2); bf16_t* ACT = (bf16_t*)(ws + O_ACT2);
  float* rpbs = (float*)smem;
  __syncthreads();
  for (int i = threadIdx.x; i < 16 * 15 * 31; i += blockDim.x) rpbs[i] = p.in[26][i];
  __syncthreads();
  const int tid_ = opaque_tid();
  const int lane = tid_ & 63, r = lane & 31, h = lane >> 5;
  const int vb_ = (gridDim.x % 8 == 0) ? (blockIdx.x & 7) * (gridDim.x >> 3) + (blockIdx.x >> 3) : blockIdx.x;
  const int wid = vb_ * 8 + (tid_ >> 6), nw = gridDim.x * 8;
  auto ident = [](int, float s) { return s; };
  for (int it = wid; it < 8192 + 1024; it += nw) {
    int b, head, half, gr; const bool lat = it < 8192;
    if (lat) { half = it & 1; head = (it >> 1) & 15; gr = (it >> 5) & 31; b = it >> 10; }
    else { const int j = it - 8192; half = 0; head = j & 15; gr = (j >> 4) & 7; b = j >> 7; }
    const size_t qrow = lat ? (size_t)b * 2048 + gr * 64 + half * 32 + r : (size_t)RL + b * 256 + gr * 32 + r;
    AttnSt st; st.O0 = zero16(); st.O1 = zero16(); st.m = -1.0e30f; st.l = 0.f;
    bf16x8 qf[4];
    _Pragma("unroll") for (int ks = 0; ks < 4; ++ks) qf[ks] = ld16(Q + qrow * 1024 + head * 64 + ks * 16 + 8 * h);
    const bf16_t* kc = Kb + (size_t)RL * 1024 + (size_t)(b * 16 + head) * 8 * 2048 + lane * 8;
    const bf16_t* vc = VtC + (size_t)(b * 16 + head) * 8 * 2048 + lane * 8;
    const bf16_t* kl = Kb + (size_t)(b * 16 + head) * 64 * 2048 + lane * 8;
    const bf16_t* vl = VtL + (size_t)(b * 16 + head) * 64 * 2048 + lane * 8;
    const int cq = half * 32 + r;
    const int cs = min(max(cq - 8, 0), 48);
    const int rs_ = min(max(gr - 4, 0), 24);
    const int nt = lat ? 24 : 8;
    auto load_tile = [&](int j, KVt& t) {
      if (j < 8) attn_load(t, kc + (size_t)j * 2048, vc + (size_t)j * 2048);
      else { const int kt = (rs_ + ((j - 8) >> 1)) * 2 + ((j - 8) & 1); attn_load(t, kl + (size_t)kt * 2048, vl + (size_t)kt * 2048); }
    };
    KVt cur, nxt;
    load_tile(0, cur);
    for (int j = 0; j < 8; ++j) {
      nxt = cur;
      if (j + 1 < nt) load_tile(j + 1, nxt);
      attn_compute(st, qf, cur, ident);
      cur = nxt;
    }
    for (int j = 8; j < nt; ++j) {
      nxt = cur;
      if (j + 1 < nt) load_tile(j + 1, nxt);
      const int krow = rs_ + ((j - 8) >> 1), ct = (j - 8) & 1;
      const float* rp = rpbs + (head * 15 + (krow - gr + 7)) * 31;
      attn_compute(st, qf, cur, [&](int i, float s) {
        const int ck = ct * 32 + crow(i, h);
        const bool ok = (ck >= cs) && (ck < cs + 16);
        const int dx = min(max(ck - cq + 15, 0), 30);
        return ok ? s + rp[dx] : -1.0e30f;
      });
      cur = nxt;
    }
    attn_finish(st, G + qrow * 1024 + head * 64, ACT + qrow * 1024 + head * 64, h);
  }
}

DI void s5_mats_phase(const Params& p) {
  char* ws = p.ws;
  const float2* POW = (const float2*)(ws + O_POW); const float2* BB = (const float2*)(ws + O_BBAR);
  bf16_t* GT = (bf16_t*)(ws + O_GT); bf16_t* MYT = (bf16_t*)(ws + O_MYT);
  const float* cre = p.in[37]; const float* cim = p.in[38]; const float* dsk = p.in[39];
  const int gt = blockIdx.x * blockDim.x + threadIdx.x, gn = gridDim.x * blockDim.x;
  for (int idx = gt; idx < 64 * 256 * 256; idx += gn) {
    const int g = idx >> 16, n = (idx >> 8) & 255, k = idx & 255;
    {
      const int dir = n >> 7, pp = (n >> 1) & 63, ri = n & 1, i = k >> 4, c = k & 15;
      const int e = dir ? i : 15 - i;
      const float2 pw = POW[((size_t)(dir * 64 + g) * 17 + e) * 64 + pp];
      const float2 bb = BB[((size_t)(dir * 64 + g) * 64 + pp) * 16 + c];
      const float zr = pw.x * bb.x - pw.y * bb.y, zi = pw.x * bb.y + pw.y * bb.x;
      GT[idx] = f2bf(ri ? zi : zr);
    }
    {
      const int j = n >> 4, o = n & 15, dir = k >> 7, pp = (k >> 1) & 63, ri = k & 1;
      const int e = dir ? 16 - j : j + 1;
      const float2 pw = POW[((size_t)(dir * 64 + g) * 17 + e) * 64 + pp];
      const size_t ci = ((size_t)(dir * 64 + g) * 16 + o) * 64 + pp;
      const float cr = cre[ci], cm = cim[ci];
      const float zr = cr * pw.x - cm * pw.y, zi = cr * pw.y + cm * pw.x;
      MYT[((size_t)g * 256 + n) * 512 + 256 + k] = f2bf(ri ? -zi : zr);
    }
  }
  for (int idx = gt; idx < 64 * 16 * 256; idx += gn) {
    const int g = idx >> 12, lag = (idx >> 8) & 15, o = (idx >> 4) & 15, c = idx & 15;
    float kf = 0.f, kb = 0.f;
    _Pragma("unroll 8") for (int pp = 0; pp < 64; ++pp) {
      {
        const float2 pw = POW[((size_t)(0 * 64 + g) * 17 + lag) * 64 + pp];
        const float2 bb = BB[((size_t)(0 * 64 + g) * 64 + pp) * 16 + c];
        const size_t ci = ((size_t)(0 * 64 + g) * 16 + o) * 64 + pp;
        const float zr = pw.x * bb.x - pw.y * bb.y, zi = pw.x * bb.y + pw.y * bb.x;
        kf += cre[ci] * zr - cim[ci] * zi;
      }
      {
        const float2 pw = POW[((size_t)(1 * 64 + g) * 17 + lag) * 64 + pp];
        const float2 bb = BB[((size_t)(1 * 64 + g) * 64 + pp) * 16 + c];
        const size_t ci = ((size_t)(1 * 64 + g) * 16 + o) * 64 + pp;
        const float zr = pw.x * bb.x - pw.y * bb.y, zi = pw.x * bb.y + pw.y * bb.x;
        kb += cre[ci] * zr - cim[ci] * zi;
      }
    }
    bf16_t* Mg = MYT + (size_t)g * 256 * 512;
    if (lag == 0) {
      const bf16_t v = f2bf(kf + kb + (o == c ? dsk[g * 16 + o] : 0.f));
      for (int j = 0; j < 16; ++j) Mg[(size_t)(j * 16 + o) * 512 + j * 16 + c] = v;
    } else {
      const bf16_t vf = f2bf(kf), vb = f2bf(kb);
      for (int i = 0; i + lag < 16; ++i) {
        Mg[(size_t)((i + lag) * 16 + o) * 512 + i * 16 + c] = vf;
        Mg[(size_t)(i * 16 + o) * 512 + (i + lag) * 16 + c] = vb;
      }
    }
  }
}

DI void s5_scan_phase(const Params& p) {
  char* ws = p.ws;
  const float2* POW = (const float2*)(ws + O_POW);
  const float* SL = (const float*)(ws + O_SLOC);
  bf16_t* ACAT = (bf16_t*)(ws + O_ACAT);
  for (int gid = blockIdx.x * blockDim.x + threadIdx.x; gid < 65536; gid += gridDim.x * blockDim.x) {
    const int pp = gid & 63, g = (gid >> 6) & 63, dir = (gid >> 12) & 1, b = gid >> 13;
    const float2 lam = POW[((size_t)(dir * 64 + g) * 17 + 16) * 64 + pp];
    float hr = 0.f, hi = 0.f;
    for (int q0 = 0; q0 < 144; q0 += 16) {
      float2 s[16];
      _Pragma("unroll") for (int j = 0; j < 16; ++j) {
        const int q = q0 + j;
        const int chunk = q < 16 ? (1024 + b * 16 + (dir ? 15 - q : q)) : (b * 128 + (dir ? 127 - (q - 16) : (q - 16)));
        s[j] = *(const float2*)(SL + ((size_t)g * NCHP + chunk) * 256 + dir * 128 + 2 * pp);
      }
      _Pragma("unroll") for (int j = 0; j < 16; ++j) {
        const int q = q0 + j;
        const int chunk = q < 16 ? (1024 + b * 16 + (dir ? 15 - q : q)) : (b * 128 + (dir ? 127 - (q - 16) : (q - 16)));
        *(unsigned*)(ACAT + ((size_t)g * NCH + chunk) * 512 + 256 + dir * 128 + 2 * pp) = pack2(hr, hi);
        const float nr = lam.x * hr - lam.y * hi + s[j].x, ni = lam.x * hi + lam.y * hr + s[j].y;
        hr = nr; hi = ni;
      }
    }
  }
}


#define XB_TMO      128
#define XB_XCNT(j)  (256  + 64 * (j))
#define XB_XSUB(j)  (1280 + 64 * (j))
#define XB_XGEN(j)  (2304 + 64 * (j))
#define XB_TOP      3328
#define XB_TOPGEN   3392
#define XCD_BAR_WORDS 3456
#define XB_SPIN_CAP (1u << 18)
#define LAS __attribute__((address_space(3)))
DI unsigned xb_ld(unsigned* p)              { return __hip_atomic_load(p, __ATOMIC_RELAXED, __HIP_MEMORY_SCOPE_AGENT); }
DI unsigned xb_add(unsigned* p, unsigned v) { return __hip_atomic_fetch_add(p, v, __ATOMIC_RELAXED, __HIP_MEMORY_SCOPE_AGENT); }
DI unsigned xb_xcc_id() { return (unsigned)__builtin_amdgcn_s_getreg((3 << 11) | 20) & 0xFu; }
#define XB_SPIN(cond, bar) do { unsigned _sp = 0; while (cond) { __builtin_amdgcn_s_sleep(1); \
    if ((++_sp & 255u) == 0u) { if (xb_ld(&(bar)[XB_TMO])) break; if (_sp > XB_SPIN_CAP) { atomicAdd(&(bar)[XB_TMO], 1u); break; } } } } while (0)
struct XcdBarrier { unsigned* bar; unsigned x; volatile LAS unsigned* st; };
DI XcdBarrier xcd_barrier_post(unsigned* bar, volatile LAS unsigned* st) {
    XcdBarrier b; b.bar = bar; b.x = xb_xcc_id(); b.st = st;
    if (threadIdx.x == 0) (void)xb_add(&bar[XB_XCNT(b.x)], 1u);
    return b;
}
DI void xcd_barrier_complete(unsigned* bar, unsigned x, unsigned& nloc, unsigned& nx) {
    const unsigned G = gridDim.x * gridDim.y * gridDim.z;
    unsigned sum, cnt, mine, sp = 0u;
    for (;;) {
        sum = 0u; cnt = 0u; mine = 0u;
#pragma unroll
        for (unsigned j = 0; j < 16; ++j) { const unsigned c = xb_ld(&bar[XB_XCNT(j)]); sum += c; cnt += (c > 0u) ? 1u : 0u; mine = (j == x) ? c : mine; }
        if (sum == G) break;
        __builtin_amdgcn_s_sleep(1);
        if ((++sp & 255u) == 0u) { if (xb_ld(&bar[XB_TMO])) break; if (sp > XB_SPIN_CAP) { atomicAdd(&bar[XB_TMO], 1u); break; } }
    }
    nloc = mine > 0u ? mine : 1u; nx = cnt > 0u ? cnt : 1u;
}
DI void xcd_barrier(const XcdBarrier& b) {
    asm volatile("s_waitcnt vmcnt(0)" ::: "memory");
    __syncthreads();
    if (threadIdx.x == 0) {
        unsigned* bar = b.bar;
        __builtin_amdgcn_s_waitcnt(0);
        unsigned nloc = b.st[0], nx = b.st[1];
        if (nloc == 0u) { xcd_barrier_complete(bar, b.x, nloc, nx); b.st[0] = nloc; b.st[1] = nx; }
        const unsigned old = xb_add(&bar[XB_XSUB(b.x)], 1u);
        const unsigned gen = old / nloc;
        if (old + 1u == (gen + 1u) * nloc) {
            __builtin_amdgcn_fence(__ATOMIC_RELEASE, "agent");
            asm volatile("s_waitcnt vmcnt(0)" ::: "memory");
            const unsigned og = xb_add(&bar[XB_TOP], 1u);
            const unsigned tg = og / nx;
            if (og + 1u == (tg + 1u) * nx) xb_add(&bar[XB_TOPGEN], 1u);
            else XB_SPIN(xb_ld(&bar[XB_TOPGEN]) == tg, bar);
            __builtin_amdgcn_fence(__ATOMIC_ACQUIRE, "agent");
            xb_add(&bar[XB_XGEN(b.x)], 1u);
            asm volatile("s_waitcnt vmcnt(0)" ::: "memory");
        } else {
            XB_SPIN(xb_ld(&bar[XB_XGEN(b.x)]) == gen, bar);
            __builtin_amdgcn_fence(__ATOMIC_ACQUIRE, "agent");
            asm volatile("s_waitcnt vmcnt(0)" ::: "memory");
        }
    }
    __syncthreads();
}

constexpr int LDS_BYTES = 147456;

__global__ void __launch_bounds__(512, 2) fwd_megakernel(Params p) {
  extern __shared__ __attribute__((aligned(16))) unsigned char lds_raw[];
  LAS unsigned char* lds = (LAS unsigned char*)lds_raw;
  char* smem = (char*)lds_raw;
  cg::grid_group grid = cg::this_grid();
  char* ws = p.ws;
  volatile LAS unsigned* xst = (volatile LAS unsigned*)(lds + 131072 + 256);
  if (threadIdx.x == 0) { xst[0] = 0u; xst[1] = 0u; }
  __syncthreads();
  XcdBarrier xb = xcd_barrier_post((unsigned*)(ws + O_BAR), xst);
#define GSYNC() xcd_barrier(xb)
  float* MOD = (float*)(ws + O_MOD);
  float* HCTX = (float*)(ws + O_HCTX);
  const bf16_t* NBUF = (const bf16_t*)(ws + O_NBUF);
  using pg8::Gemm;

  phase0(p, smem);
  grid.sync();
  norm_phase(p.in[0], p.in[2], p.in[6], MOD, (bf16_t*)(ws + O_NBUF0));
  GSYNC();
  {
    EpiL0In e{(bf16_t*)(ws + O_U0), (bf16_t*)(ws + O_G0)};
    Gemm g{(const bf16_t*)(ws + O_NBUF0), (const bf16_t*)(ws + O_WT_IN0), 1024, 1024, 1024, 72, 11, 1, 0, 0, 0};
    pg8::gemm_phase(lds, g, e);
  }
  GSYNC();
  lru_phase(p, smem);
  GSYNC();
  {
    EpiOut e{p.in[0], p.in[2], p.out, HCTX, MOD + 2048};
    Gemm g{(const bf16_t*)(ws + O_ACT0), (const bf16_t*)(ws + O_WT_OUT0), 2816, 2816, 2816, 72, 4, 1, 0, 0, 0};
    pg8::gemm_phase(lds, g, e);
  }
  GSYNC();
  norm_phase(p.out, HCTX, p.in[18], MOD + 9 * 3072, (bf16_t*)(ws + O_NBUF));
  GSYNC();
  {
    EpiL1 e{(bf16_t*)(ws + O_Q1), (bf16_t*)(ws + O_QR1), (bf16_t*)(ws + O_K1), (bf16_t*)(ws + O_G1), (const float*)(ws + O_ROPEC), (const float*)(ws + O_ROPES)};
    Gemm g{NBUF, (const bf16_t*)(ws + O_WT_IN1), 1024, 1024, 1024, 72, 9, 1, 0, 0, 0};
    pg8::gemm_phase(lds, g, e);
    EpiV<4> ev{(bf16_t*)(ws + O_VTL1), (bf16_t*)(ws + O_VTC1)};
    Gemm gv{(const bf16_t*)(ws + O_WT_IN1) + (size_t)2304 * 1024, NBUF, 1024, 1024, 1024, 1, 72, 1, 0, 0, 256 - 136};
    pg8::gemm_phase(lds, gv, ev);
  }
  GSYNC();
  swa_phase(p);
  GSYNC();
  {
    EpiOut e{p.out, HCTX, p.out, HCTX, MOD + 9 * 3072 + 2048};
    Gemm g{(const bf16_t*)(ws + O_ACT1), (const bf16_t*)(ws + O_WT_OUT1), 1024, 1024, 1024, 72, 4, 1, 0, 0, 0};
    pg8::gemm_phase(lds, g, e);
  }
  GSYNC();
  norm_phase(p.out, HCTX, p.in[24], MOD + 2 * 9 * 3072, (bf16_t*)(ws + O_NBUF));
  GSYNC();
  {
    EpiL2 e{(bf16_t*)(ws + O_Q2), (bf16_t*)(ws + O_K2), (bf16_t*)(ws + O_G2)};
    Gemm g{NBUF, (const bf16_t*)(ws + O_WT_IN2), 1024, 1024, 1024, 72, 12, 1, 0, 0, 0};
    pg8::gemm_phase(lds, g, e);
    EpiV<16> ev{(bf16_t*)(ws + O_VTL2), (bf16_t*)(ws + O_VTC2)};
    Gemm gv{(const bf16_t*)(ws + O_WT_IN2) + (size_t)3072 * 1024, NBUF, 1024, 1024, 1024, 4, 72, 1, 0, 0, 256 - 96};
    pg8::gemm_phase(lds, gv, ev);
  }
  GSYNC();
  na_phase(p, smem);
  GSYNC();
  {
    EpiOut e{p.out, HCTX, p.out, HCTX, MOD + 2 * 9 * 3072 + 2048};
    Gemm g{(const bf16_t*)(ws + O_ACT2), (const bf16_t*)(ws + O_WT_OUT2), 1024, 1024, 1024, 72, 4, 1, 0, 0, 0};
    pg8::gemm_phase(lds, g, e);
  }
  GSYNC();
  norm_phase(p.out, HCTX, p.in[30], MOD + 3 * 9 * 3072, (bf16_t*)(ws + O_NBUF));
  s5_mats_phase(p);
  GSYNC();
  {
    EpiL3In e{(bf16_t*)(ws + O_ACAT), (bf16_t*)(ws + O_G3)};
    Gemm g{NBUF, (const bf16_t*)(ws + O_WT_IN3), 1024, 1024, 1024, 72, 8, 1, 0, 0, 0};
    pg8::gemm_phase(lds, g, e);
  }
  GSYNC();
  {
    EpiS5State e{(float*)(ws + O_SLOC)};
    Gemm g{(const bf16_t*)(ws + O_ACAT), (const bf16_t*)(ws + O_GT), 512, 256, 256, 5, 1, 64, NCH * 512, 256 * 256, 0};
    pg8::gemm_phase(lds, g, e);
  }
  GSYNC();
  s5_scan_phase(p);
  GSYNC();
  {
    EpiS5Y e{(bf16_t*)(ws + O_YG)};
    Gemm g{(const bf16_t*)(ws + O_ACAT), (const bf16_t*)(ws + O_MYT), 512, 512, 512, 4, 1, 64, NCH * 512, 256 * 512, 0};
    pg8::gemm_phase(lds, g, e);
  }
  GSYNC();
  {
    EpiGlu e{(const bf16_t*)(ws + O_YG), (const bf16_t*)(ws + O_G3), p.in[41], (bf16_t*)(ws + O_ACT3)};
    Gemm g{(const bf16_t*)(ws + O_YG), (const bf16_t*)(ws + O_WT_GLU), 1024, 1024, 1024, 64, 4, 1, 0, 0, 0};
    pg8::gemm_phase(lds, g, e);
  }
  GSYNC();
  {
    EpiOut e{p.out, HCTX, p.out, HCTX, MOD + 3 * 9 * 3072 + 2048};
    Gemm g{(const bf16_t*)(ws + O_ACT3), (const bf16_t*)(ws + O_WT_OUT3), 1024, 1024, 1024, 64, 4, 1, 0, 0, 0};
    pg8::gemm_phase(lds, g, e);
  }
  GSYNC();
  final_norm_phase(p.out, p.in[43]);
}

extern "C" void kernel_launch(void* const* d_in, const int* in_sizes, int n_in, void* d_out, int out_size, void* d_ws, size_t ws_size,
                              hipStream_t stream) {
  static int grid_blocks = 0;
  if (!grid_blocks) {
    int dev = 0, cus = 0, per_cu = 0;
    (void)hipGetDevice(&dev);
    (void)hipDeviceGetAttribute(&cus, hipDeviceAttributeMultiprocessorCount, dev);
    if (hipFuncSetAttribute((const void*)fwd_megakernel, hipFuncAttributeMaxDynamicSharedMemorySize, LDS_BYTES) != hipSuccess) { fprintf(stderr, "kernel_launch: hipFuncSetAttribute failed\n"); grid_blocks = -1; return; }
    (void)hipOccupancyMaxActiveBlocksPerMultiprocessor(&per_cu, (const void*)fwd_megakernel, 512, LDS_BYTES);
    (void)hipGetLastError();
    grid_blocks = cus;
  }
  if (grid_blocks < 0) return;
  if (n_in != 44 || ws_size < WS_END) { fprintf(stderr, "kernel_launch: unexpected n_in %d or ws_size %zu < %zu\n", n_in, ws_size, (size_t)WS_END); return; }
  Params p{};
  for (int i = 0; i < 44; ++i) p.in[i] = (const float*)d_in[i];
  p.out = (float*)d_out;
  p.ws = (char*)d_ws;
  if (hipMemsetAsync((char*)d_ws + O_BAR, 0, 16384, stream) != hipSuccess) { fprintf(stderr, "memset failed\n"); return; }
  void* args[] = {&p};
  hipError_t e = hipLaunchCooperativeKernel((void*)fwd_megakernel, dim3(grid_blocks), dim3(512), args, LDS_BYTES, stream);
  if (e != hipSuccess) fprintf(stderr, "cooperative launch failed: %s (grid %d)\n", hipGetErrorString(e), grid_blocks);
}
```

Measured before the change: 1.872 ms.

## Fold RMSNorm and adaLN modulation into GEMM epilogues and drop norm phases

The residual-update epilogue now also writes a pre-scaled bf16 copy of the next layer's normalized input and accumulates per-row sum of squares with atomics. The following input-projection epilogues apply rsqrt scaling and a folded shift bias, using modulation-folded weights computed in a new modfold phase. This removes the separate norm phases and several grid syncs. It also overlaps the S5 scan with the Y GEMM when 256 blocks run, moves table and transpose work earlier, and double-buffers the scan loads. The trade-off is atomic traffic, extra weight-folding work, and changed rounding order.

```diff
diff --git a/kernel.hip b/kernel.hip
--- a/kernel.hip
+++ b/kernel.hip
@@ -39,7 +39,10 @@
 constexpr size_t O_POW = O_ROPES + (size_t)2048 * 32 * 4;
 constexpr size_t O_BBAR = O_POW + (size_t)2 * 64 * 17 * 64 * 8;
 constexpr size_t O_HCTX = O_BBAR + (size_t)2 * 64 * 64 * 16 * 8;
-constexpr size_t O_BAR = O_HCTX + (size_t)RC * 1024 * 4;
+constexpr size_t O_SS = O_HCTX + (size_t)RC * 1024 * 4;
+constexpr size_t O_GS = O_SS + (size_t)3 * R * 4;
+constexpr size_t O_SHW = O_GS + (size_t)3 * 9 * 1024 * 4;
+constexpr size_t O_BAR = O_SHW + (size_t)3 * 9 * 4096 * 4;
 constexpr size_t O_DYN = O_BAR + 16384;
 constexpr size_t O_U0 = O_DYN;
 constexpr size_t O_G0 = O_U0 + (size_t)R * LW * 2;
@@ -58,7 +61,7 @@
 constexpr size_t O_VTL2 = O_K2 + (size_t)R * 1024 * 2;
 constexpr size_t O_VTC2 = O_VTL2 + (size_t)8 * 16 * 64 * 2048 * 2;
 constexpr size_t O_G2 = O_VTC2 + (size_t)8 * 16 * 64 * 256 * 2;
-constexpr size_t O_ACT2 = O_NBUF;
+constexpr size_t O_ACT2 = O_Q2;
 constexpr size_t O_SLOC = O_DYN;
 constexpr size_t O_YG = O_DYN;
 constexpr size_t O_ACT3 = O_YG + (size_t)RL * 1024 * 2;
@@ -93,6 +96,7 @@
   return 0.5f * x * (1.f + t);
 }
 DI int opaque_tid() { int t = threadIdx.x; asm volatile("" : "+v"(t)); return t; }
+constexpr float QSCALE = 0.125f * 1.4426950408889634f;
 DI int crow(int i, int h) { return (i & 3) + 8 * (i >> 2) + 4 * h; }
 DI f32x16 zero16() { f32x16 z; _Pragma("unroll") for (int i = 0; i < 16; ++i) z[i] = 0.f; return z; }
 DI void sincos_rev(float rev, float& s, float& c) { rev = rev - rintf(rev); s = __builtin_amdgcn_sinf(rev); c = __builtin_amdgcn_cosf(rev); }
@@ -219,6 +223,7 @@
 typedef f32x4 AccT[2][2][4][2];
 
 DI void asm_fence() { asm volatile("" ::: "memory"); }
+#define EPI_ROWS4 _Pragma("unroll") for (int ai = 0; ai < 2; ++ai) if ((asm_fence(), true)) _Pragma("unroll") for (int m = 0; m < 4; ++m)
 #define EPI_ROWS _Pragma("unroll") for (int ai = 0; ai < 2; ++ai) _Pragma("unroll") for (int m = 0; m < 4; ++m) if ((asm_fence(), true))
 DI u32x4 pack8f(const f32x4& a, const f32x4& b) { u32x4 w; w[0] = pack2(a[0], a[1]); w[1] = pack2(a[2], a[3]); w[2] = pack2(b[0], b[1]); w[3] = pack2(b[2], b[3]); return w; }
 DI size_t k_off(int t, int d) { return (size_t)(t >> 5) * 2048 + (((d >> 4) * 64 + ((d >> 3) & 1) * 32 + (t & 31)) << 3) + (d & 7); }
@@ -229,53 +234,93 @@
   DI void operator()(const AccT& acc, const Unit& u, int wr, int wc, int fr, int fq) const {
     EPI_ROWS { const int row = u.pm * 256 + ai * 128 + wr * 64 + m * 16 + fr;
       _Pragma("unroll") for (int bj = 0; bj < 2; ++bj) { const int c0 = u.pn * 256 + bj * 128 + wc * 32 + 8 * fq;
-        bf16_t* dst = c0 < LW ? U0 + (size_t)row * LW + c0 : G0 + (size_t)row * LW + (c0 - LW);
+        const bool isu = u.pn * 256 + bj * 128 < LW;
+        bf16_t* dst = isu ? U0 + (size_t)row * LW + c0 : G0 + (size_t)row * LW + (c0 - LW);
         *(u32x4*)dst = pack8f(acc[ai][bj][m][0], acc[ai][bj][m][1]); } }
   }
 };
 
+template <bool NEXT>
 struct EpiOut {
   static constexpr bool PERM = false;
   const float* in_lat; const float* in_ctx; float* out_lat; float* out_ctx; const float* gate;
+  const float* gs; bf16_t* NB_; float* ss;
   DI void operator()(const AccT& acc, const Unit& u, int wr, int wc, int fr, int fq) const {
     const int rb = u.pm * 256;
-    const float* src; float* dst; const float* g; int rr;
-    if (rb < RL) { src = in_lat; dst = out_lat; rr = rb; g = gate + (size_t)(rb >> 11) * 3072; }
-    else { src = in_ctx; dst = out_ctx; rr = rb - RL; g = gate + (size_t)8 * 3072; }
-    EPI_ROWS { const int row = rr + ai * 128 + wr * 64 + m * 16 + fr;
-      _Pragma("unroll") for (int bj = 0; bj < 2; ++bj) _Pragma("unroll") for (int n = 0; n < 2; ++n) {
-        const int c = u.pn * 256 + bj * 128 + wc * 32 + 16 * n + 4 * fq;
-        const f32x4 hv = *(const f32x4*)(src + (size_t)row * 1024 + c), gv = *(const f32x4*)(g + c);
-        *(f32x4*)(dst + (size_t)row * 1024 + c) = hv + gv * acc[ai][bj][m][n]; } }
+    const float* src; float* dst; const float* g; const float* gsv; int rr;
+    if (rb < RL) { src = in_lat; dst = out_lat; rr = rb; g = gate + (size_t)(rb >> 11) * 3072; gsv = gs + (size_t)(rb >> 11) * 1024; }
+    else { src = in_ctx; dst = out_ctx; rr = rb - RL; g = gate + (size_t)8 * 3072; gsv = gs + (size_t)8 * 1024; }
+    const int cb = u.pn * 256 + wc * 32 + 4 * fq;
+    f32x4 gv[4], sv[4];
+    _Pragma("unroll") for (int q = 0; q < 4; ++q) { gv[q] = *(const f32x4*)(g + cb + (q >> 1) * 128 + (q & 1) * 16); if (NEXT) sv[q] = *(const f32x4*)(gsv + cb + (q >> 1) * 128 + (q & 1) * 16); }
+    const int r0 = rr + wr * 64 + fr;
+    f32x4 hc[4], hn[4];
+    _Pragma("unroll") for (int q = 0; q < 4; ++q) hc[q] = *(const f32x4*)(src + (size_t)r0 * 1024 + cb + (q >> 1) * 128 + (q & 1) * 16);
+    _Pragma("unroll") for (int r_ = 0; r_ < 8; ++r_) {
+      const int ai = r_ >> 2, m = r_ & 3, row = r0 + 128 * ai + 16 * m;
+      if (r_ + 1 < 8) { const int rown = r0 + 128 * ((r_ + 1) >> 2) + 16 * ((r_ + 1) & 3);
+        _Pragma("unroll") for (int q = 0; q < 4; ++q) hn[q] = *(const f32x4*)(src + (size_t)rown * 1024 + cb + (q >> 1) * 128 + (q & 1) * 16); }
+      float sq = 0.f;
+      _Pragma("unroll") for (int q = 0; q < 4; ++q) {
+        const int c = cb + (q >> 1) * 128 + (q & 1) * 16;
+        const f32x4 o = hc[q] + gv[q] * acc[ai][q >> 1][m][q & 1];
+        *(f32x4*)(dst + (size_t)row * 1024 + c) = o;
+        if (NEXT) {
+          u32x2 w; w[0] = pack2(o[0] * sv[q][0], o[1] * sv[q][1]); w[1] = pack2(o[2] * sv[q][2], o[3] * sv[q][3]);
+          *(u32x2*)(NB_ + (size_t)(row - rr + rb) * 1024 + c) = w;
+          sq += o[0] * o[0] + o[1] * o[1] + o[2] * o[2] + o[3] * o[3];
+        }
+      }
+      if (NEXT) {
+        sq += __shfl_xor(sq, 16); sq += __shfl_xor(sq, 32);
+        if (fq == 0) atomicAdd(ss + (row - rr + rb), sq);
+      }
+      asm_fence();
+      _Pragma("unroll") for (int q = 0; q < 4; ++q) hc[q] = hn[q];
+    }
   }
 };
 
 struct EpiL1 {
   static constexpr bool PERM = true;
-  bf16_t *Q, *QR, *Kb, *G; const float *rc, *rs;
+  bf16_t *Q, *QR, *Kb, *G; const float *rc, *rs; const float* ss; const float* shw;
   DI void operator()(const AccT& acc, const Unit& u, int wr, int wc, int fr, int fq) const {
     const int rb = u.pm * 256; const bool lat = rb < RL;
-    EPI_ROWS { const int row = rb + ai * 128 + wr * 64 + m * 16 + fr;
-      _Pragma("unroll") for (int bj = 0; bj < 2; ++bj) { const int c0 = u.pn * 256 + bj * 128 + wc * 32 + 8 * fq;
-        const f32x4 v0 = acc[ai][bj][m][0], v1 = acc[ai][bj][m][1];
-        if (c0 < 1280) {
-          const int d0 = (c0 & 63) >> 1;
-          float x1[4] = {v0[0], v0[2], v1[0], v1[2]}, x2[4] = {v0[1], v0[3], v1[1], v1[3]};
+    const float* sh = shw + (size_t)(lat ? (rb >> 11) : 8) * 4096;
+    const int r0 = rb + wr * 64 + fr;
+    float rstd[8];
+    _Pragma("unroll") for (int r_ = 0; r_ < 8; ++r_) rstd[r_] = ss[r0 + 128 * (r_ >> 2) + 16 * (r_ & 3)];
+    _Pragma("unroll") for (int r_ = 0; r_ < 8; ++r_) rstd[r_] = rsqrtf(rstd[r_] * (1.f / 1024.f) + 1e-6f);
+    const bool qk = u.pn * 256 < 1280;
+    f32x4 b1[2], b2v[2];
+    int c0s[2], d0s[2];
+    _Pragma("unroll") for (int bj = 0; bj < 2; ++bj) {
+      const int c0 = u.pn * 256 + bj * 128 + wc * 32 + 8 * fq; c0s[bj] = c0; d0s[bj] = (c0 & 63) >> 1;
+      if (qk) { const int oc = (c0 & ~63) + d0s[bj]; b1[bj] = *(const f32x4*)(sh + oc); b2v[bj] = *(const f32x4*)(sh + oc + 32); }
+      else { b1[bj] = *(const f32x4*)(sh + c0 + 256); b2v[bj] = *(const f32x4*)(sh + c0 + 260); }
+    }
+    f32x4 cc, sc, cn, sn;
+    if (qk && lat) { const int t = r0 & 2047; cc = *(const f32x4*)(rc + t * 32 + d0s[0]); sc = *(const f32x4*)(rs + t * 32 + d0s[0]); }
+    _Pragma("unroll") for (int r_ = 0; r_ < 8; ++r_) {
+      const int ai = r_ >> 2, m = r_ & 3, row = r0 + 128 * ai + 16 * m;
+      if (qk && lat && r_ + 1 < 8) { const int tn = (r0 + 128 * ((r_ + 1) >> 2) + 16 * ((r_ + 1) & 3)) & 2047;
+        cn = *(const f32x4*)(rc + tn * 32 + d0s[0]); sn = *(const f32x4*)(rs + tn * 32 + d0s[0]); }
+      _Pragma("unroll") for (int bj = 0; bj < 2; ++bj) { const int c0 = c0s[bj], d0 = d0s[bj];
+        const f32x4 v0 = acc[ai][bj][m][0] * rstd[r_], v1 = acc[ai][bj][m][1] * rstd[r_];
+        if (qk) {
+          float x1[4] = {v0[0] + b1[bj][0], v0[2] + b1[bj][1], v1[0] + b1[bj][2], v1[2] + b1[bj][3]}, x2[4] = {v0[1] + b2v[bj][0], v0[3] + b2v[bj][1], v1[1] + b2v[bj][2], v1[3] + b2v[bj][3]};
           float y1[4], y2[4];
-          int t = 0;
-          if (lat) {
-            t = row & 2047;
-            const f32x4 c4 = *(const f32x4*)(rc + t * 32 + d0), s4 = *(const f32x4*)(rs + t * 32 + d0);
-            _Pragma("unroll") for (int j = 0; j < 4; ++j) { y1[j] = x1[j] * c4[j] - x2[j] * s4[j]; y2[j] = x2[j] * c4[j] + x1[j] * s4[j]; }
-          } else { t = (row - RL) & 255; _Pragma("unroll") for (int j = 0; j < 4; ++j) { y1[j] = x1[j]; y2[j] = x2[j]; } }
-          if (c0 < 1024) {
+          int t;
+          if (lat) { t = row & 2047; _Pragma("unroll") for (int j = 0; j < 4; ++j) { y1[j] = x1[j] * cc[j] - x2[j] * sc[j]; y2[j] = x2[j] * cc[j] + x1[j] * sc[j]; } }
+          else { t = (row - RL) & 255; _Pragma("unroll") for (int j = 0; j < 4; ++j) { y1[j] = x1[j]; y2[j] = x2[j]; } }
+          if (u.pn < 4) {
             const size_t o = (size_t)row * 1024 + (c0 & ~63) + d0;
-            u32x2 a, b2; a[0] = pack2(x1[0] * 0.125f, x1[1] * 0.125f); a[1] = pack2(x1[2] * 0.125f, x1[3] * 0.125f);
-            b2[0] = pack2(x2[0] * 0.125f, x2[1] * 0.125f); b2[1] = pack2(x2[2] * 0.125f, x2[3] * 0.125f);
+            u32x2 a, b2; a[0] = pack2(x1[0] * QSCALE, x1[1] * QSCALE); a[1] = pack2(x1[2] * QSCALE, x1[3] * QSCALE);
+            b2[0] = pack2(x2[0] * QSCALE, x2[1] * QSCALE); b2[1] = pack2(x2[2] * QSCALE, x2[3] * QSCALE);
             *(u32x2*)(Q + o) = a; *(u32x2*)(Q + o + 32) = b2;
             if (lat) {
-              a[0] = pack2(y1[0] * 0.125f, y1[1] * 0.125f); a[1] = pack2(y1[2] * 0.125f, y1[3] * 0.125f);
-              b2[0] = pack2(y2[0] * 0.125f, y2[1] * 0.125f); b2[1] = pack2(y2[2] * 0.125f, y2[3] * 0.125f);
+              a[0] = pack2(y1[0] * QSCALE, y1[1] * QSCALE); a[1] = pack2(y1[2] * QSCALE, y1[3] * QSCALE);
+              b2[0] = pack2(y2[0] * QSCALE, y2[1] * QSCALE); b2[1] = pack2(y2[2] * QSCALE, y2[3] * QSCALE);
               *(u32x2*)(QR + o) = a; *(u32x2*)(QR + o + 32) = b2;
             }
           } else {
@@ -285,26 +330,39 @@
             *(u32x2*)(kh + k_off(t, d0)) = a; *(u32x2*)(kh + k_off(t, d0 + 32)) = b2;
           }
         } else {
-          *(u32x4*)(G + (size_t)row * 1024 + (c0 - 1280)) = pack8f(v0, v1);
-        } } }
+          *(u32x4*)(G + (size_t)row * 1024 + (c0 - 1280)) = pack8f(v0 + b1[bj], v1 + b2v[bj]);
+        } }
+      asm_fence();
+      cc = cn; sc = sn;
+    }
   }
 };
 
-template <int H>
+template <int H, int VCOL0  >
 struct EpiV {
   static constexpr bool PERM = true;
-  bf16_t *VtL, *VtC;
+  bf16_t *VtL, *VtC; const float* ss; const float* shw;
   DI void operator()(const AccT& acc, const Unit& u, int wr, int wc, int fr, int fq) const {
     const bool latn = u.pn * 256 < RL;
     bf16_t* basep = latn ? VtL : VtC;
     const int tsh = latn ? 11 : 8, tiles = latn ? 64 : 8;
     const int nb = (latn ? u.pn * 256 : u.pn * 256 - RL) + wc * 32 + 8 * fq;
+    f32x4 r0[2], r1[2];
+    _Pragma("unroll") for (int bj = 0; bj < 2; ++bj) {
+      const float* sp = ss + u.pn * 256 + bj * 128 + wc * 32 + 8 * fq;
+      const f32x4 a = *(const f32x4*)sp, b2 = *(const f32x4*)(sp + 4);
+      _Pragma("unroll") for (int j = 0; j < 4; ++j) { r0[bj][j] = rsqrtf(a[j] * (1.f / 1024.f) + 1e-6f); r1[bj][j] = rsqrtf(b2[j] * (1.f / 1024.f) + 1e-6f); }
+    }
+    const int vb0 = latn ? (nb >> tsh) : 8;
+    float biasr[8];
+    _Pragma("unroll") for (int r_ = 0; r_ < 8; ++r_) biasr[r_] = shw[(size_t)vb0 * 4096 + VCOL0 + u.pm * 256 + (r_ >> 2) * 128 + wr * 64 + (r_ & 3) * 16 + fr];
     EPI_ROWS { const int rowd = u.pm * 256 + ai * 128 + wr * 64 + m * 16 + fr, head = rowd >> 6, d = rowd & 63;
       const unsigned rowoff = (unsigned)(((d >> 5) * 128 + (d & 31)) << 3);
       _Pragma("unroll") for (int bj = 0; bj < 2; ++bj) { const int nn = nb + bj * 128;
         const int bidx = nn >> tsh, t = nn & ((1 << tsh) - 1);
+        const float bias = biasr[ai * 4 + m];
         const unsigned off = (unsigned)(((bidx * H + head) * tiles + (t >> 5)) * 2048) + rowoff + (unsigned)((((t & 31) >> 4) * 64) << 3) + (unsigned)(((t >> 3) & 1) * 4);
-        const f32x4 v0 = acc[ai][bj][m][0], v1 = acc[ai][bj][m][1];
+        const f32x4 v0 = acc[ai][bj][m][0] * r0[bj] + bias, v1 = acc[ai][bj][m][1] * r1[bj] + bias;
         u32x2 a, b2; a[0] = pack2(v0[0], v0[1]); a[1] = pack2(v0[2], v0[3]); b2[0] = pack2(v1[0], v1[1]); b2[1] = pack2(v1[2], v1[3]);
         *(u32x2*)(basep + off) = a; *(u32x2*)(basep + off + 256) = b2; } }
   }
@@ -312,32 +370,50 @@
 
 struct EpiL2 {
   static constexpr bool PERM = true;
-  bf16_t *Q, *Kb, *G;
+  bf16_t *Q, *Kb, *G; const float* ss; const float* shw;
   DI void operator()(const AccT& acc, const Unit& u, int wr, int wc, int fr, int fq) const {
     const int rb = u.pm * 256; const bool lat = rb < RL;
-    EPI_ROWS { const int row = rb + ai * 128 + wr * 64 + m * 16 + fr;
+    const float* sh = shw + (size_t)(lat ? (rb >> 11) : 8) * 4096;
+    const int r0 = rb + wr * 64 + fr;
+    float rstd[8];
+    _Pragma("unroll") for (int r_ = 0; r_ < 8; ++r_) rstd[r_] = ss[r0 + 128 * (r_ >> 2) + 16 * (r_ & 3)];
+    _Pragma("unroll") for (int r_ = 0; r_ < 8; ++r_) rstd[r_] = rsqrtf(rstd[r_] * (1.f / 1024.f) + 1e-6f);
+    f32x4 b1[2], b2v[2];
+    _Pragma("unroll") for (int bj = 0; bj < 2; ++bj) { const int c0 = u.pn * 256 + bj * 128 + wc * 32 + 8 * fq, oc = u.pn < 8 ? c0 : c0 + 1024;
+      b1[bj] = *(const f32x4*)(sh + oc); b2v[bj] = *(const f32x4*)(sh + oc + 4); }
+    _Pragma("unroll") for (int r_ = 0; r_ < 8; ++r_) { const int ai = r_ >> 2, m = r_ & 3, row = r0 + 128 * ai + 16 * m;
       _Pragma("unroll") for (int bj = 0; bj < 2; ++bj) { const int c0 = u.pn * 256 + bj * 128 + wc * 32 + 8 * fq;
-        const f32x4 v0 = acc[ai][bj][m][0], v1 = acc[ai][bj][m][1];
-        if (c0 < 1024) *(u32x4*)(Q + (size_t)row * 1024 + c0) = pack8f(v0 * 0.125f, v1 * 0.125f);
-        else if (c0 < 2048) {
+        const f32x4 v0 = acc[ai][bj][m][0] * rstd[r_] + b1[bj], v1 = acc[ai][bj][m][1] * rstd[r_] + b2v[bj];
+        if (u.pn < 4) *(u32x4*)(Q + (size_t)row * 1024 + c0) = pack8f(v0 * QSCALE, v1 * QSCALE);
+        else if (u.pn < 8) {
           const int hd = (c0 - 1024) >> 6, d0 = c0 & 63;
           bf16_t* kh; int t;
           if (lat) { kh = Kb + (size_t)((row >> 11) * 16 + hd) * 64 * 2048; t = row & 2047; }
           else { const int rr = row - RL; kh = Kb + (size_t)RL * 1024 + (size_t)((rr >> 8) * 16 + hd) * 8 * 2048; t = rr & 255; }
           *(u32x4*)(kh + k_off(t, d0)) = pack8f(v0, v1);
-        } else *(u32x4*)(G + (size_t)row * 1024 + (c0 - 2048)) = pack8f(v0, v1); } }
+        } else *(u32x4*)(G + (size_t)row * 1024 + (c0 - 2048)) = pack8f(v0, v1); }
+      asm_fence(); }
   }
 };
 
 struct EpiL3In {
   static constexpr bool PERM = true;
-  bf16_t *ACAT, *G;
+  bf16_t *ACAT, *G; const float* ss; const float* shw;
   DI void operator()(const AccT& acc, const Unit& u, int wr, int wc, int fr, int fq) const {
-    EPI_ROWS { const int row = u.pm * 256 + ai * 128 + wr * 64 + m * 16 + fr;
+    const int rb = u.pm * 256;
+    const float* sh = shw + (size_t)(rb < RL ? (rb >> 11) : 8) * 4096;
+    const int r0 = rb + wr * 64 + fr;
+    float rstd[8];
+    _Pragma("unroll") for (int r_ = 0; r_ < 8; ++r_) rstd[r_] = ss[r0 + 128 * (r_ >> 2) + 16 * (r_ & 3)];
+    _Pragma("unroll") for (int r_ = 0; r_ < 8; ++r_) rstd[r_] = rsqrtf(rstd[r_] * (1.f / 1024.f) + 1e-6f);
+    f32x4 b1[2], b2v[2];
+    _Pragma("unroll") for (int bj = 0; bj < 2; ++bj) { const int c0 = u.pn * 256 + bj * 128 + wc * 32 + 8 * fq; b1[bj] = *(const f32x4*)(sh + c0); b2v[bj] = *(const f32x4*)(sh + c0 + 4); }
+    _Pragma("unroll") for (int r_ = 0; r_ < 8; ++r_) { const int ai = r_ >> 2, m = r_ & 3, row = r0 + 128 * ai + 16 * m;
       _Pragma("unroll") for (int bj = 0; bj < 2; ++bj) { const int c0 = u.pn * 256 + bj * 128 + wc * 32 + 8 * fq;
-        const u32x4 w = pack8f(acc[ai][bj][m][0], acc[ai][bj][m][1]);
-        if (c0 < 1024) *(u32x4*)(ACAT + ((size_t)(c0 >> 4) * NCH + (row >> 4)) * 512 + (row & 15) * 16 + (c0 & 15)) = w;
-        else if (row < RL) *(u32x4*)(G + (size_t)row * 1024 + (c0 - 1024)) = w; } }
+        const u32x4 w = pack8f(acc[ai][bj][m][0] * rstd[r_] + b1[bj], acc[ai][bj][m][1] * rstd[r_] + b2v[bj]);
+        if (u.pn < 4) *(u32x4*)(ACAT + ((size_t)(c0 >> 4) * NCH + (row >> 4)) * 512 + (row & 15) * 16 + (c0 & 15)) = w;
+        else if (rb < RL) *(u32x4*)(G + (size_t)row * 1024 + (c0 - 1024)) = w; }
+      asm_fence(); }
   }
 };
 
@@ -368,18 +444,28 @@
   static constexpr bool PERM = true;
   const bf16_t *YG, *G; const float* gb; bf16_t* ACT;
   DI void operator()(const AccT& acc, const Unit& u, int wr, int wc, int fr, int fq) const {
-    EPI_ROWS { const int row = u.pm * 256 + ai * 128 + wr * 64 + m * 16 + fr;
-      _Pragma("unroll") for (int bj = 0; bj < 2; ++bj) { const int c0 = u.pn * 256 + bj * 128 + wc * 32 + 8 * fq;
-        const size_t idx = (size_t)row * 1024 + c0;
-        const u32x4 y = *(const u32x4*)(YG + idx), gg = *(const u32x4*)(G + idx);
-        const f32x4 b0 = *(const f32x4*)(gb + c0), b1 = *(const f32x4*)(gb + c0 + 4);
+    const int r0 = u.pm * 256 + wr * 64 + fr, cb = u.pn * 256 + wc * 32 + 8 * fq;
+    f32x4 b0[2], b1[2];
+    _Pragma("unroll") for (int bj = 0; bj < 2; ++bj) { b0[bj] = *(const f32x4*)(gb + cb + bj * 128); b1[bj] = *(const f32x4*)(gb + cb + bj * 128 + 4); }
+    u32x4 yc[2], gc[2], yn[2], gn_[2];
+    _Pragma("unroll") for (int bj = 0; bj < 2; ++bj) { yc[bj] = *(const u32x4*)(YG + (size_t)r0 * 1024 + cb + bj * 128); gc[bj] = *(const u32x4*)(G + (size_t)r0 * 1024 + cb + bj * 128); }
+    _Pragma("unroll") for (int r_ = 0; r_ < 8; ++r_) {
+      const int ai = r_ >> 2, m = r_ & 3, row = r0 + 128 * ai + 16 * m;
+      if (r_ + 1 < 8) { const int rown = r0 + 128 * ((r_ + 1) >> 2) + 16 * ((r_ + 1) & 3);
+        _Pragma("unroll") for (int bj = 0; bj < 2; ++bj) { yn[bj] = *(const u32x4*)(YG + (size_t)rown * 1024 + cb + bj * 128); gn_[bj] = *(const u32x4*)(G + (size_t)rown * 1024 + cb + bj * 128); } }
+      _Pragma("unroll") for (int bj = 0; bj < 2; ++bj) {
+        const u32x4 y = yc[bj], gg = gc[bj];
         const f32x4 v0 = acc[ai][bj][m][0], v1 = acc[ai][bj][m][1];
         u32x4 w;
-        w[0] = pack2(bflo(y[0]) * sigm(v0[0] + b0[0]) * silu(bflo(gg[0])), bfhi(y[0]) * sigm(v0[1] + b0[1]) * silu(bfhi(gg[0])));
-        w[1] = pack2(bflo(y[1]) * sigm(v0[2] + b0[2]) * silu(bflo(gg[1])), bfhi(y[1]) * sigm(v0[3] + b0[3]) * silu(bfhi(gg[1])));
-        w[2] = pack2(bflo(y[2]) * sigm(v1[0] + b1[0]) * silu(bflo(gg[2])), bfhi(y[2]) * sigm(v1[1] + b1[1]) * silu(bfhi(gg[2])));
-        w[3] = pack2(bflo(y[3]) * sigm(v1[2] + b1[2]) * silu(bflo(gg[3])), bfhi(y[3]) * sigm(v1[3] + b1[3]) * silu(bfhi(gg[3])));
-        *(u32x4*)(ACT + idx) = w; } }
+        w[0] = pack2(bflo(y[0]) * sigm(v0[0] + b0[bj][0]) * silu(bflo(gg[0])), bfhi(y[0]) * sigm(v0[1] + b0[bj][1]) * silu(bfhi(gg[0])));
+        w[1] = pack2(bflo(y[1]) * sigm(v0[2] + b0[bj][2]) * silu(bflo(gg[1])), bfhi(y[1]) * sigm(v0[3] + b0[bj][3]) * silu(bfhi(gg[1])));
+        w[2] = pack2(bflo(y[2]) * sigm(v1[0] + b1[bj][0]) * silu(bflo(gg[2])), bfhi(y[2]) * sigm(v1[1] + b1[bj][1]) * silu(bfhi(gg[2])));
+        w[3] = pack2(bflo(y[3]) * sigm(v1[2] + b1[bj][2]) * silu(bflo(gg[3])), bfhi(y[3]) * sigm(v1[3] + b1[bj][3]) * silu(bfhi(gg[3])));
+        *(u32x4*)(ACT + (size_t)row * 1024 + cb + bj * 128) = w;
+      }
+      asm_fence();
+      _Pragma("unroll") for (int bj = 0; bj < 2; ++bj) { yc[bj] = yn[bj]; gc[bj] = gn_[bj]; }
+    }
   }
 };
 
@@ -402,8 +488,7 @@
   t.k0 = tk_i * 64; t.n0 = (tile - tk_i * tn) * 64;
   t.ldd = K;
   int drow = t.n0;
-  if (j >= T0 && j < T1) { t.ldd = 2816; t.dup = 1; }
-  else if (j >= T1 && j < T2) {
+  if (j >= T1 && j < T2) {
     if (t.n0 < 1280) t.perm = 1;
     else if (t.n0 < 1536) drow = 2304 + (t.n0 - 1280);
     else drow = t.n0 - 256;
@@ -413,6 +498,33 @@
   }
   t.dst = base + (size_t)drow * t.ldd + t.k0;
   return t;
+}
+
+DI void transpose_range(const Params& p, char* smem, int j0, int j1, int first_blk, int skew) {
+  if ((int)blockIdx.x < first_blk) return;
+  float* smf = (float*)smem;
+  const int G = (int)gridDim.x - first_blk;
+  const int c = threadIdx.x & 63, rr = threadIdx.x >> 6, kp = threadIdx.x & 31, nb = threadIdx.x >> 5;
+  int j = j0 + ((int)blockIdx.x - first_blk + G - (skew % G)) % G;
+  float v[8];
+  TrJob cur{};
+  __syncthreads();
+  if (j < j1) { cur = tr_job(p, j); _Pragma("unroll") for (int i = 0; i < 8; ++i) v[i] = cur.W[(size_t)(cur.k0 + i * 8 + rr) * cur.N + cur.n0 + c]; }
+  for (; j < j1; j += G) {
+    _Pragma("unroll") for (int i = 0; i < 8; ++i) smf[(i * 8 + rr) * 65 + c] = v[i];
+    const TrJob me = cur;
+    if (j + G < j1) { cur = tr_job(p, j + G); _Pragma("unroll") for (int i = 0; i < 8; ++i) v[i] = cur.W[(size_t)(cur.k0 + i * 8 + rr) * cur.N + cur.n0 + c]; }
+    __syncthreads();
+    _Pragma("unroll") for (int i = 0; i < 4; ++i) {
+      const int n = nb + 16 * i;
+      const int dr = me.perm ? (((n & 31) << 1) | (n >> 5)) : n;
+      const unsigned w = pack2(smf[(2 * kp) * 65 + n], smf[(2 * kp + 1) * 65 + n]);
+      bf16_t* d = me.dst + (size_t)dr * me.ldd + 2 * kp;
+      *(unsigned*)d = w;
+      if (me.dup) *(unsigned*)(d + 1408) = w;
+    }
+    __syncthreads();
+  }
 }
 
 DI void phase0(const Params& p, char* smem) {
@@ -450,31 +562,13 @@
     }
     __syncthreads();
   }
-  {
-    constexpr int NTL = 16 * 44 + 22 * 16 + 16 * 40 + 256 + 16 * 64 + 256 + 16 * 32 + 256 + 256;
-    const int G = gridDim.x;
-    const int c = threadIdx.x & 63, rr = threadIdx.x >> 6, kp = threadIdx.x & 31, nb = threadIdx.x >> 5;
-    int j = (blockIdx.x + G - (384 % G)) % G;
-    float v[8];
-    TrJob cur{};
-    if (j < NTL) { cur = tr_job(p, j); _Pragma("unroll") for (int i = 0; i < 8; ++i) v[i] = cur.W[(size_t)(cur.k0 + i * 8 + rr) * cur.N + cur.n0 + c]; }
-    for (; j < NTL; j += G) {
-      _Pragma("unroll") for (int i = 0; i < 8; ++i) smf[(i * 8 + rr) * 65 + c] = v[i];
-      const TrJob me = cur;
-      if (j + G < NTL) { cur = tr_job(p, j + G); _Pragma("unroll") for (int i = 0; i < 8; ++i) v[i] = cur.W[(size_t)(cur.k0 + i * 8 + rr) * cur.N + cur.n0 + c]; }
-      __syncthreads();
-      _Pragma("unroll") for (int i = 0; i < 4; ++i) {
-        const int n = nb + 16 * i;
-        const int dr = me.perm ? (((n & 31) << 1) | (n >> 5)) : n;
-        const unsigned w = pack2(smf[(2 * kp) * 65 + n], smf[(2 * kp + 1) * 65 + n]);
-        bf16_t* d = me.dst + (size_t)dr * me.ldd + 2 * kp;
-        *(unsigned*)d = w;
-        if (me.dup) *(unsigned*)(d + 1408) = w;
-      }
-      __syncthreads();
-    }
-  }
-  const int gt = blockIdx.x * blockDim.x + threadIdx.x, gn = gridDim.x * blockDim.x;
+  transpose_range(p, smem, 0, 16 * 44, gridDim.x == 256 ? 128 : 0, 0);
+}
+
+DI void tables_phase(const Params& p, int first_blk) {
+  if ((int)blockIdx.x < first_blk) return;
+  char* ws = p.ws;
+  const int gt = ((int)blockIdx.x - first_blk) * blockDim.x + threadIdx.x, gn = ((int)gridDim.x - first_blk) * blockDim.x;
   {
     bf16_t* WG = (bf16_t*)(ws + O_WG);
     for (int idx = gt; idx < 16 * 2 * 192 * 96; idx += gn) {
@@ -485,6 +579,7 @@
       WG[idx] = f2bf(v);
     }
   }
+  { float* SS = (float*)(ws + O_SS); for (int idx = gt; idx < 3 * R; idx += gn) SS[idx] = 0.f; }
   {
     float* RCt = (float*)(ws + O_ROPEC); float* RSt = (float*)(ws + O_ROPES);
     for (int idx = gt; idx < 2048 * 32; idx += gn) {
@@ -521,25 +616,76 @@
   }
 }
 
+DI void modfold_phase(const Params& p, char* smem) {
+  char* ws = p.ws;
+  const float* MOD = (const float*)(ws + O_MOD);
+  float* GS = (float*)(ws + O_GS);
+  float* SHW = (float*)(ws + O_SHW);
+  const int NT_ = blockDim.x;
+  for (int idx = blockIdx.x * NT_ + threadIdx.x; idx < 3 * 9 * 1024; idx += gridDim.x * NT_) {
+    const int k = idx & 1023, lv = idx >> 10, l = lv / 9 + 1, v = lv - (l - 1) * 9;
+    const float* gn = l == 1 ? p.in[18] : l == 2 ? p.in[24] : p.in[30];
+    GS[idx] = gn[k] * (1.f + MOD[(size_t)(l * 9 + v) * 3072 + 1024 + k]);
+  }
+  float* smf = (float*)smem;
+  float* sv = smf;
+  float* red = smf + 9 * 1024;
+  for (int job = (int)gridDim.x - 1 - (int)blockIdx.x; job < 80 + 128 + 64; job += gridDim.x) {
+    int l, n0; const float* W; int N;
+    if (job < 80) { l = 1; n0 = job * 32; W = p.in[19]; N = 2560; }
+    else if (job < 208) { l = 2; n0 = (job - 80) * 32; W = p.in[25]; N = 4096; }
+    else { l = 3; n0 = (job - 208) * 32; W = p.in[31]; N = 2048; }
+    __syncthreads();
+    for (int idx = threadIdx.x; idx < 9 * 1024; idx += NT_) sv[idx] = MOD[(size_t)(l * 9 + (idx >> 10)) * 3072 + (idx & 1023)];
+    __syncthreads();
+    const int col = threadIdx.x & 31, ks = threadIdx.x >> 5;
+    float a[9];
+    _Pragma("unroll") for (int v = 0; v < 9; ++v) a[v] = 0.f;
+    for (int kb = ks * 64; kb < ks * 64 + 64; kb += 16) {
+      float wv[16];
+      _Pragma("unroll") for (int u = 0; u < 16; ++u) wv[u] = W[(size_t)(kb + u) * N + n0 + col];
+      _Pragma("unroll") for (int u = 0; u < 16; ++u) _Pragma("unroll") for (int v = 0; v < 9; ++v) a[v] += sv[v * 1024 + kb + u] * wv[u];
+    }
+    _Pragma("unroll") for (int v = 0; v < 9; ++v) red[(ks * 9 + v) * 32 + col] = a[v];
+    __syncthreads();
+    for (int idx = threadIdx.x; idx < 9 * 32; idx += NT_) {
+      const int v = idx >> 5, cc = idx & 31;
+      float sum = 0.f;
+      _Pragma("unroll") for (int q = 0; q < 16; ++q) sum += red[(q * 9 + v) * 32 + cc];
+      SHW[(size_t)((l - 1) * 9 + v) * 4096 + n0 + cc] = sum;
+    }
+  }
+  __syncthreads();
+}
+
 DI void norm_phase(const float* lat, const float* ctx, const float* gn, const float* mod  , bf16_t* NB_) {
   const int tid_ = opaque_tid();
   const int lane = tid_ & 63;
   const int w0 = blockIdx.x * 8 + (tid_ >> 6), nw = gridDim.x * 8;
-  for (int row = w0; row < R; row += nw) {
-    const float* src; const float* m;
-    if (row < RL) { src = lat + (size_t)row * 1024; m = mod + (size_t)(row >> 11) * 3072; }
-    else { src = ctx + (size_t)(row - RL) * 1024; m = mod + (size_t)8 * 3072; }
-    f32x4 v[4]; float ss = 0.f;
-    _Pragma("unroll") for (int i = 0; i < 4; ++i) { v[i] = *(const f32x4*)(src + (i * 64 + lane) * 4); ss += v[i][0] * v[i][0] + v[i][1] * v[i][1] + v[i][2] * v[i][2] + v[i][3] * v[i][3]; }
-    _Pragma("unroll") for (int o = 32; o >= 1; o >>= 1) ss += __shfl_xor(ss, o);
-    const float rstd = rsqrtf(ss * (1.f / 1024.f) + 1e-6f);
-    _Pragma("unroll") for (int i = 0; i < 4; ++i) {
-      const int k = (i * 64 + lane) * 4;
-      const f32x4 g = *(const f32x4*)(gn + k), sh = *(const f32x4*)(m + k), sc = *(const f32x4*)(m + 1024 + k);
-      u32x2 o;
-      o[0] = pack2(v[i][0] * rstd * g[0] * (1.f + sc[0]) + sh[0], v[i][1] * rstd * g[1] * (1.f + sc[1]) + sh[1]);
-      o[1] = pack2(v[i][2] * rstd * g[2] * (1.f + sc[2]) + sh[2], v[i][3] * rstd * g[3] * (1.f + sc[3]) + sh[3]);
-      *(u32x2*)(NB_ + (size_t)row * 1024 + k) = o;
+  for (int row0 = w0 * 2; row0 < R; row0 += nw * 2) {
+    f32x4 v[2][4]; float ss[2] = {0.f, 0.f};
+    const float* m[2];
+    _Pragma("unroll") for (int q = 0; q < 2; ++q) {
+      const int row = row0 + q;
+      const float* src;
+      if (row < RL) { src = lat + (size_t)row * 1024; m[q] = mod + (size_t)(row >> 11) * 3072; }
+      else { src = ctx + (size_t)(row - RL) * 1024; m[q] = mod + (size_t)8 * 3072; }
+      _Pragma("unroll") for (int i = 0; i < 4; ++i) v[q][i] = *(const f32x4*)(src + (i * 64 + lane) * 4);
+    }
+    _Pragma("unroll") for (int q = 0; q < 2; ++q) {
+      _Pragma("unroll") for (int i = 0; i < 4; ++i) ss[q] += v[q][i][0] * v[q][i][0] + v[q][i][1] * v[q][i][1] + v[q][i][2] * v[q][i][2] + v[q][i][3] * v[q][i][3];
+      _Pragma("unroll") for (int o = 32; o >= 1; o >>= 1) ss[q] += __shfl_xor(ss[q], o);
+    }
+    _Pragma("unroll") for (int q = 0; q < 2; ++q) {
+      const float rstd = rsqrtf(ss[q] * (1.f / 1024.f) + 1e-6f);
+      _Pragma("unroll") for (int i = 0; i < 4; ++i) {
+        const int k = (i * 64 + lane) * 4;
+        const f32x4 g = *(const f32x4*)(gn + k), sh = *(const f32x4*)(m[q] + k), sc = *(const f32x4*)(m[q] + 1024 + k);
+        u32x2 o;
+        o[0] = pack2(v[q][i][0] * rstd * g[0] * (1.f + sc[0]) + sh[0], v[q][i][1] * rstd * g[1] * (1.f + sc[1]) + sh[1]);
+        o[1] = pack2(v[q][i][2] * rstd * g[2] * (1.f + sc[2]) + sh[2], v[q][i][3] * rstd * g[3] * (1.f + sc[3]) + sh[3]);
+        *(u32x2*)(NB_ + (size_t)(row0 + q) * 1024 + k) = o;
+      }
     }
   }
 }
@@ -548,17 +694,21 @@
   const int tid_ = opaque_tid();
   const int lane = tid_ & 63;
   const int w0 = blockIdx.x * 8 + (tid_ >> 6), nw = gridDim.x * 8;
-  for (int row = w0; row < RL; row += nw) {
-    float* src = H + (size_t)row * 1024;
-    f32x4 v[4]; float ss = 0.f;
-    _Pragma("unroll") for (int i = 0; i < 4; ++i) { v[i] = *(const f32x4*)(src + (i * 64 + lane) * 4); ss += v[i][0] * v[i][0] + v[i][1] * v[i][1] + v[i][2] * v[i][2] + v[i][3] * v[i][3]; }
-    _Pragma("unroll") for (int o = 32; o >= 1; o >>= 1) ss += __shfl_xor(ss, o);
-    const float rstd = rsqrtf(ss * (1.f / 1024.f) + 1e-6f);
-    _Pragma("unroll") for (int i = 0; i < 4; ++i) {
-      const int k = (i * 64 + lane) * 4;
-      const f32x4 g = *(const f32x4*)(gn + k);
-      f32x4 o; o[0] = v[i][0] * rstd * g[0]; o[1] = v[i][1] * rstd * g[1]; o[2] = v[i][2] * rstd * g[2]; o[3] = v[i][3] * rstd * g[3];
-      *(f32x4*)(src + k) = o;
+  for (int row0 = w0 * 2; row0 < RL; row0 += nw * 2) {
+    f32x4 v[2][4]; float ss[2] = {0.f, 0.f};
+    _Pragma("unroll") for (int q = 0; q < 2; ++q) _Pragma("unroll") for (int i = 0; i < 4; ++i) v[q][i] = *(const f32x4*)(H + (size_t)(row0 + q) * 1024 + (i * 64 + lane) * 4);
+    _Pragma("unroll") for (int q = 0; q < 2; ++q) {
+      _Pragma("unroll") for (int i = 0; i < 4; ++i) ss[q] += v[q][i][0] * v[q][i][0] + v[q][i][1] * v[q][i][1] + v[q][i][2] * v[q][i][2] + v[q][i][3] * v[q][i][3];
+      _Pragma("unroll") for (int o = 32; o >= 1; o >>= 1) ss[q] += __shfl_xor(ss[q], o);
+    }
+    _Pragma("unroll") for (int q = 0; q < 2; ++q) {
+      const float rstd = rsqrtf(ss[q] * (1.f / 1024.f) + 1e-6f);
+      _Pragma("unroll") for (int i = 0; i < 4; ++i) {
+        const int k = (i * 64 + lane) * 4;
+        const f32x4 g = *(const f32x4*)(gn + k);
+        f32x4 o; o[0] = v[q][i][0] * rstd * g[0]; o[1] = v[q][i][1] * rstd * g[1]; o[2] = v[q][i][2] * rstd * g[2]; o[3] = v[q][i][3] * rstd * g[3];
+        *(f32x4*)(H + (size_t)(row0 + q) * 1024 + k) = o;
+      }
     }
   }
 }
@@ -575,9 +725,9 @@
   const bf16_t* U0 = (const bf16_t*)(ws + O_U0);
   const bf16_t* G0 = (const bf16_t*)(ws + O_G0);
   const int tid = tid_ & 255, lane = tid & 63, w = tid >> 6, col = lane & 15, quad = lane >> 4;
-  for (int item = blockIdx.x * 2 + sub; item < 512; item += gridDim.x * 2) {
-    const int half = item & 1, dir = (item >> 1) & 1, k = (item >> 2) & 15, b = item >> 6;
-    bf16_t* ACT = (bf16_t*)(ws + O_ACT0) + dir * LW;
+  for (int item = blockIdx.x; item < 256; item += gridDim.x) {
+    const int half = item & 1, dir = sub, k = (item >> 1) & 15, b = item >> 5;
+    bf16_t* ACT = (bf16_t*)(ws + O_ACT0);
     __syncthreads();
     {
       const u32x4* src = (const u32x4*)((const bf16_t*)(ws + O_WG) + ((size_t)(k * 2 + dir) * 192 + half * 96) * 96);
@@ -598,24 +748,28 @@
     _Pragma("unroll") for (int t = 0; t < 4; ++t) { cw[t][0] = p.in[8][t * LW + k * 88 + 2 * cp]; cw[t][1] = p.in[8][t * LW + k * 88 + 2 * cp + 1]; }
     cb2[0] = p.in[9][k * 88 + 2 * cp]; cb2[1] = p.in[9][k * 88 + 2 * cp + 1];
     float carry = 0.f;
-    unsigned un[19];
+    unsigned un[19]; unsigned unmask = 0u;
     auto tile_info = [&](int ti, int& rowbase, int& L, int& t0) {
       if (ti < 4) { rowbase = RL + b * 256; L = 256; t0 = (dir ? 3 - ti : ti) * 64; }
       else { rowbase = b * 2048; L = 2048; t0 = (dir ? 31 - (ti - 4) : (ti - 4)) * 64; }
     };
     auto prefetch = [&](int ti) {
       int rowbase, L, t0; tile_info(ti, rowbase, L, t0);
+      const unsigned* ub = (const unsigned*)(U0 + (size_t)rowbase * LW + k * 88 + 2 * cp);
+      const int tb = t0 + 16 * (run < 4 ? run : 3) - 2;
+      unsigned vm = 0u;
       _Pragma("unroll") for (int i = 0; i < 19; ++i) {
-        const int tt = t0 + 16 * run - 2 + i;
-        unsigned v = 0u;
-        if (tid < 176 && tt >= 0 && tt < L) v = *(const unsigned*)(U0 + (size_t)(rowbase + tt) * LW + k * 88 + 2 * cp);
-        un[i] = v;
-      }
+        const int tt = tb + i;
+        un[i] = ub[(unsigned)min(max(tt, 0), L - 1) * (unsigned)(LW / 2)];
+        vm |= (tt >= 0 && tt < L) ? (1u << i) : 0u;
+      }
+      unmask = vm;
     };
     prefetch(0);
     for (int ti = 0; ti < 36; ++ti) {
       int rowbase, L, t0; tile_info(ti, rowbase, L, t0);
       if (tid < 176) {
+        if (unmask != 0x7ffffu) { _Pragma("unroll") for (int i = 0; i < 19; ++i) un[i] = ((unmask >> i) & 1u) ? un[i] : 0u; }
         _Pragma("unroll") for (int t = 0; t < 16; ++t) {
           const float y0 = cb2[0] + cw[0][0] * bflo(un[t]) + cw[1][0] * bflo(un[t + 1]) + cw[2][0] * bflo(un[t + 2]) + cw[3][0] * bflo(un[t + 3]);
           const float y1 = cb2[1] + cw[0][1] * bfhi(un[t]) + cw[1][1] * bfhi(un[t + 1]) + cw[2][1] * bfhi(un[t + 2]) + cw[3][1] * bfhi(un[t + 3]);
@@ -627,8 +781,17 @@
       _Pragma("unroll") for (int c = 0; c < 3; ++c) {
         const int ch = 48 * half + 16 * c + col;
         _Pragma("unroll") for (int j = 0; j < 4; ++j)
-          gv[c][j] = ch < 88 ? G0[(size_t)(rowbase + t0 + 16 * w + 4 * quad + j) * LW + k * 88 + ch] : (bf16_t)0;
-      }
+          gv[c][j] = G0[(unsigned)(rowbase + t0 + 16 * w + 4 * quad) * (unsigned)LW + (unsigned)(j * LW + k * 88 + min(ch, 87))];
+      }
+      const bool second = ti < 4 ? (ti >= 2) : (ti >= 20);
+      const bool adjacent = (ti == 2) || (ti == 20);
+      bf16_t pv[3][4];
+      if (second && !adjacent) {
+        _Pragma("unroll") for (int c = 0; c < 3; ++c) {
+          const int ch = 48 * half + 16 * c + col;
+          _Pragma("unroll") for (int j = 0; j < 4; ++j) pv[c][j] = ACT[(unsigned)(rowbase + t0 + 16 * w + 4 * quad) * (unsigned)LW + (unsigned)(j * LW + k * 88 + min(ch, 87))];
+        }
+      } else { _Pragma("unroll") for (int c = 0; c < 3; ++c) _Pragma("unroll") for (int j = 0; j < 4; ++j) pv[c][j] = (bf16_t)0; }
       __syncthreads();
       bf16x8 af[3];
       _Pragma("unroll") for (int ks = 0; ks < 3; ++ks) af[ks] = *(const bf16x8*)(Uc + (16 * w + col) * 96 + ks * 32 + quad * 8);
@@ -658,7 +821,15 @@
           aggA[(4 * w + quad) * 48 + 16 * c + col] = ac[c][0]; aggH[(4 * w + quad) * 48 + 16 * c + col] = hl[c][0];
         }
       }
+      asm volatile("s_waitcnt vmcnt(0)" ::: "memory");
       __syncthreads();
+      if (adjacent) {
+        _Pragma("unroll") for (int c = 0; c < 3; ++c) {
+          const int ch = 48 * half + 16 * c + col;
+          _Pragma("unroll") for (int j = 0; j < 4; ++j)
+            pv[c][j] = ACT[(unsigned)(rowbase + t0 + 16 * w + 4 * quad) * (unsigned)LW + (unsigned)(j * LW + k * 88 + min(ch, 87))];
+        }
+      }
       if (tid < 48) {
         float A_[16], H_[16];
         _Pragma("unroll") for (int s_ = 0; s_ < 16; ++s_) { A_[s_] = aggA[s_ * 48 + tid]; H_[s_] = aggH[s_ * 48 + tid]; }
@@ -673,12 +844,13 @@
         if (ch < 88) {
           const float cin = aggA[(4 * w + quad) * 48 + 16 * c + col];
           _Pragma("unroll") for (int j = 0; j < 4; ++j) {
-            const size_t idx = (size_t)(rowbase + t0 + 16 * w + 4 * quad + j) * (2 * LW) + k * 88 + ch;
+            const unsigned idx = (unsigned)(rowbase + t0 + 16 * w + 4 * quad) * (unsigned)LW + (unsigned)(j * LW + k * 88 + ch);
             const float hv = hl[c][j] + ac[c][j] * cin;
-            ACT[idx] = f2bf(hv * silu(bf2f(gv[c][j])));
+            ACT[idx] = f2bf(hv * silu(bf2f(gv[c][j])) + bf2f(pv[c][j]));
           }
         }
       }
+
     }
   }
 }
@@ -705,36 +877,49 @@
   _Pragma("unroll") for (int i = 0; i < 16; ++i) { S[i] = fmod(i, S[i]); mx = fmaxf(mx, S[i]); }
   mx = fmaxf(mx, __shfl_xor(mx, 32));
   const float mn = fmaxf(st.m, mx);
-  const float alpha = __expf(st.m - mn);
-  st.m = mn;
   float ls = 0.f;
   f32x16 P;
-  _Pragma("unroll") for (int i = 0; i < 16; ++i) { P[i] = __expf(S[i] - mn); ls += P[i]; }
-  st.l = st.l * alpha + ls;
-  _Pragma("unroll") for (int i = 0; i < 16; ++i) { st.O0[i] *= alpha; st.O1[i] *= alpha; }
+  _Pragma("unroll") for (int i = 0; i < 16; ++i) { P[i] = __builtin_amdgcn_exp2f(S[i] - mn); ls += P[i]; }
+  if (__builtin_amdgcn_ballot_w64(mn > st.m) != 0ull) {
+    const float alpha = __builtin_amdgcn_exp2f(st.m - mn);
+    st.m = mn;
+    st.l *= alpha;
+    _Pragma("unroll") for (int i = 0; i < 16; ++i) { st.O0[i] *= alpha; st.O1[i] *= alpha; }
+  }
+  st.l += ls;
   const bf16x8 p0 = pack8(P, 0), p1 = pack8(P, 1);
   st.O0 = MFMA32(t.v00, p0, st.O0); st.O0 = MFMA32(t.v01, p1, st.O0);
   st.O1 = MFMA32(t.v10, p0, st.O1); st.O1 = MFMA32(t.v11, p1, st.O1);
 }
 
-DI void attn_finish(AttnSt& st, const bf16_t* Grow  , bf16_t* Arow  , int h) {
+struct GPre { u32x2 g0[4], g1[4]; };
+DI void attn_gload(GPre& gp, const bf16_t* Grow  , int h) {
+  _Pragma("unroll") for (int q = 0; q < 4; ++q) { gp.g0[q] = *(const u32x2*)(Grow + 8 * q + 4 * h); gp.g1[q] = *(const u32x2*)(Grow + 32 + 8 * q + 4 * h); }
+}
+DI void attn_finish(AttnSt& st, const GPre& gp, bf16_t* Arow  , int h) {
   const float lt = st.l + __shfl_xor(st.l, 32);
   const float inv = frcp(lt);
+  unsigned w0[4][2], w1[4][2];
   _Pragma("unroll") for (int q = 0; q < 4; ++q) {
-    const int d0 = 8 * q + 4 * h;
+    const u32x2 g0 = gp.g0[q], g1 = gp.g1[q];
+    w0[q][0] = pack2(st.O0[4 * q + 0] * inv * silu(bflo(g0[0])), st.O0[4 * q + 1] * inv * silu(bfhi(g0[0])));
+    w0[q][1] = pack2(st.O0[4 * q + 2] * inv * silu(bflo(g0[1])), st.O0[4 * q + 3] * inv * silu(bfhi(g0[1])));
+    w1[q][0] = pack2(st.O1[4 * q + 0] * inv * silu(bflo(g1[0])), st.O1[4 * q + 1] * inv * silu(bfhi(g1[0])));
+    w1[q][1] = pack2(st.O1[4 * q + 2] * inv * silu(bflo(g1[1])), st.O1[4 * q + 3] * inv * silu(bfhi(g1[1])));
+  }
+  _Pragma("unroll") for (int qp = 0; qp < 2; ++qp) {
+    const int q = 2 * qp;
     {
-      const u32x2 g = *(const u32x2*)(Grow + d0);
-      u32x2 o;
-      o[0] = pack2(st.O0[4 * q + 0] * inv * silu(bflo(g[0])), st.O0[4 * q + 1] * inv * silu(bfhi(g[0])));
-      o[1] = pack2(st.O0[4 * q + 2] * inv * silu(bflo(g[1])), st.O0[4 * q + 3] * inv * silu(bfhi(g[1])));
-      *(u32x2*)(Arow + d0) = o;
+      const auto s0 = __builtin_amdgcn_permlane32_swap(w0[q][0], w0[q + 1][0], false, false);
+      const auto s1 = __builtin_amdgcn_permlane32_swap(w0[q][1], w0[q + 1][1], false, false);
+      u32x4 o; o[0] = s0[0]; o[1] = s1[0]; o[2] = s0[1]; o[3] = s1[1];
+      *(u32x4*)(Arow + 8 * q + 8 * h) = o;
     }
     {
-      const u32x2 g = *(const u32x2*)(Grow + 32 + d0);
-      u32x2 o;
-      o[0] = pack2(st.O1[4 * q + 0] * inv * silu(bflo(g[0])), st.O1[4 * q + 1] * inv * silu(bfhi(g[0])));
-      o[1] = pack2(st.O1[4 * q + 2] * inv * silu(bflo(g[1])), st.O1[4 * q + 3] * inv * silu(bfhi(g[1])));
-      *(u32x2*)(Arow + 32 + d0) = o;
+      const auto s0 = __builtin_amdgcn_permlane32_swap(w1[q][0], w1[q + 1][0], false, false);
+      const auto s1 = __builtin_amdgcn_permlane32_swap(w1[q][1], w1[q + 1][1], false, false);
+      u32x4 o; o[0] = s0[0]; o[1] = s1[0]; o[2] = s0[1]; o[3] = s1[1];
+      *(u32x4*)(Arow + 32 + 8 * q + 8 * h) = o;
     }
   }
 }
@@ -756,9 +941,10 @@
     else { const int j = it - 8192; g4 = j & 3; qt = (j >> 2) & 7; kvh = (j >> 5) & 3; b = j >> 7; }
     const int head = kvh * 4 + g4;
     const size_t qrow = lat ? (size_t)b * 2048 + qt * 32 + r : (size_t)RL + b * 256 + qt * 32 + r;
-    AttnSt st; st.O0 = zero16(); st.O1 = zero16(); st.m = sink[head]; st.l = h == 0 ? 1.f : 0.f;
+    AttnSt st; st.O0 = zero16(); st.O1 = zero16(); st.m = sink[head] * 1.4426950408889634f; st.l = h == 0 ? 1.f : 0.f;
     bf16x8 qf[4], qfr[4];
     _Pragma("unroll") for (int ks = 0; ks < 4; ++ks) qf[ks] = ld16(Q + qrow * 1024 + head * 64 + ks * 16 + 8 * h);
+    GPre gp; attn_gload(gp, G + qrow * 1024 + head * 64, h);
     if (lat) { _Pragma("unroll") for (int ks = 0; ks < 4; ++ks) qfr[ks] = ld16(QR + qrow * 1024 + head * 64 + ks * 16 + 8 * h); }
     else { _Pragma("unroll") for (int ks = 0; ks < 4; ++ks) qfr[ks] = qf[ks]; }
     const bf16_t* kc = Kb + (size_t)RL * 256 + (size_t)(b * 4 + kvh) * 8 * 2048 + lane * 8;
@@ -782,11 +968,14 @@
     for (int j = 8; j < nt; ++j) {
       nxt = cur;
       if (j + 1 < nt) load_tile(j + 1, nxt);
-      const int dq = qt * 32 + r - (kt_lo + j - 8) * 32;
-      attn_compute(st, qfr, cur, [&](int i, float s) { const int d = dq - crow(i, h); return (d <= 128 && d >= -128) ? s : -1.0e30f; });
+      const int kt = kt_lo + j - 8;
+      if (kt == qt - 4 || kt == qt + 4) {
+        const int dq = qt * 32 + r - kt * 32;
+        attn_compute(st, qfr, cur, [&](int i, float s) { const int d = dq - crow(i, h); return (d <= 128 && d >= -128) ? s : -1.0e30f; });
+      } else attn_compute(st, qfr, cur, ident);
       cur = nxt;
     }
-    attn_finish(st, G + qrow * 1024 + head * 64, ACT + qrow * 1024 + head * 64, h);
+    attn_finish(st, gp, ACT + qrow * 1024 + head * 64, h);
   }
 }
 
@@ -795,9 +984,9 @@
   const bf16_t* Q = (const bf16_t*)(ws + O_Q2); const bf16_t* Kb = (const bf16_t*)(ws + O_K2);
   const bf16_t* VtL = (const bf16_t*)(ws + O_VTL2); const bf16_t* VtC = (const bf16_t*)(ws + O_VTC2);
   const bf16_t* G = (const bf16_t*)(ws + O_G2); bf16_t* ACT = (bf16_t*)(ws + O_ACT2);
-  float* rpbs = (float*)smem;
+  float* rpbs = (float*)smem + 64;
   __syncthreads();
-  for (int i = threadIdx.x; i < 16 * 15 * 31; i += blockDim.x) rpbs[i] = p.in[26][i];
+  for (int i = threadIdx.x; i < 16 * 15 * 31; i += blockDim.x) rpbs[i] = p.in[26][i] * 1.4426950408889634f;
   __syncthreads();
   const int tid_ = opaque_tid();
   const int lane = tid_ & 63, r = lane & 31, h = lane >> 5;
@@ -812,6 +1001,7 @@
     AttnSt st; st.O0 = zero16(); st.O1 = zero16(); st.m = -1.0e30f; st.l = 0.f;
     bf16x8 qf[4];
     _Pragma("unroll") for (int ks = 0; ks < 4; ++ks) qf[ks] = ld16(Q + qrow * 1024 + head * 64 + ks * 16 + 8 * h);
+    GPre gp; attn_gload(gp, G + qrow * 1024 + head * 64, h);
     const bf16_t* kc = Kb + (size_t)RL * 1024 + (size_t)(b * 16 + head) * 8 * 2048 + lane * 8;
     const bf16_t* vc = VtC + (size_t)(b * 16 + head) * 8 * 2048 + lane * 8;
     const bf16_t* kl = Kb + (size_t)(b * 16 + head) * 64 * 2048 + lane * 8;
@@ -832,47 +1022,69 @@
       attn_compute(st, qf, cur, ident);
       cur = nxt;
     }
-    for (int j = 8; j < nt; ++j) {
+    unsigned okm[2] = {0u, 0u};
+    _Pragma("unroll") for (int ct = 0; ct < 2; ++ct) _Pragma("unroll") for (int i = 0; i < 16; ++i) {
+      const int ck = ct * 32 + crow(i, h);
+      okm[ct] |= ((ck >= cs) && (ck < cs + 16)) ? (1u << i) : 0u;
+    }
+    const int dxb = 4 * h - cq + 15;
+    for (int j = 8; j < nt; j += 2) {
+      const int krow = rs_ + ((j - 8) >> 1);
+      const float* rp = rpbs + (head * 15 + (krow - gr + 7)) * 31 + dxb;
       nxt = cur;
-      if (j + 1 < nt) load_tile(j + 1, nxt);
-      const int krow = rs_ + ((j - 8) >> 1), ct = (j - 8) & 1;
-      const float* rp = rpbs + (head * 15 + (krow - gr + 7)) * 31;
-      attn_compute(st, qf, cur, [&](int i, float s) {
-        const int ck = ct * 32 + crow(i, h);
-        const bool ok = (ck >= cs) && (ck < cs + 16);
-        const int dx = min(max(ck - cq + 15, 0), 30);
-        return ok ? s + rp[dx] : -1.0e30f;
-      });
+      load_tile(j + 1, nxt);
+      attn_compute(st, qf, cur, [&](int i, float s) { const float sb = s + rp[(i & 3) + 8 * (i >> 2)]; return ((okm[0] >> i) & 1u) ? sb : -1.0e30f; });
       cur = nxt;
-    }
-    attn_finish(st, G + qrow * 1024 + head * 64, ACT + qrow * 1024 + head * 64, h);
-  }
-}
-
-DI void s5_mats_phase(const Params& p) {
+      if (j + 2 < nt) load_tile(j + 2, nxt);
+      attn_compute(st, qf, cur, [&](int i, float s) { const float sb = s + rp[32 + (i & 3) + 8 * (i >> 2)]; return ((okm[1] >> i) & 1u) ? sb : -1.0e30f; });
+      cur = nxt;
+    }
+    attn_finish(st, gp, ACT + qrow * 1024 + head * 64, h);
+  }
+}
+
+DI void s5_mats_phase(const Params& p, int which, int first_blk) {
+  if ((int)blockIdx.x < first_blk) return;
   char* ws = p.ws;
   const float2* POW = (const float2*)(ws + O_POW); const float2* BB = (const float2*)(ws + O_BBAR);
   bf16_t* GT = (bf16_t*)(ws + O_GT); bf16_t* MYT = (bf16_t*)(ws + O_MYT);
   const float* cre = p.in[37]; const float* cim = p.in[38]; const float* dsk = p.in[39];
-  const int gt = blockIdx.x * blockDim.x + threadIdx.x, gn = gridDim.x * blockDim.x;
-  for (int idx = gt; idx < 64 * 256 * 256; idx += gn) {
-    const int g = idx >> 16, n = (idx >> 8) & 255, k = idx & 255;
-    {
-      const int dir = n >> 7, pp = (n >> 1) & 63, ri = n & 1, i = k >> 4, c = k & 15;
-      const int e = dir ? i : 15 - i;
-      const float2 pw = POW[((size_t)(dir * 64 + g) * 17 + e) * 64 + pp];
-      const float2 bb = BB[((size_t)(dir * 64 + g) * 64 + pp) * 16 + c];
-      const float zr = pw.x * bb.x - pw.y * bb.y, zi = pw.x * bb.y + pw.y * bb.x;
-      GT[idx] = f2bf(ri ? zi : zr);
-    }
-    {
-      const int j = n >> 4, o = n & 15, dir = k >> 7, pp = (k >> 1) & 63, ri = k & 1;
-      const int e = dir ? 16 - j : j + 1;
-      const float2 pw = POW[((size_t)(dir * 64 + g) * 17 + e) * 64 + pp];
-      const size_t ci = ((size_t)(dir * 64 + g) * 16 + o) * 64 + pp;
-      const float cr = cre[ci], cm = cim[ci];
-      const float zr = cr * pw.x - cm * pw.y, zi = cr * pw.y + cm * pw.x;
-      MYT[((size_t)g * 256 + n) * 512 + 256 + k] = f2bf(ri ? -zi : zr);
+  const int gt = ((int)blockIdx.x - first_blk) * blockDim.x + threadIdx.x, gn = ((int)gridDim.x - first_blk) * blockDim.x;
+  if (which == 2) {
+    for (int idx0 = gt; idx0 < 64 * 256 * 256; idx0 += 4 * gn) {
+      float2 pw1[4], bb1[4];
+      _Pragma("unroll") for (int u = 0; u < 4; ++u) {
+        const int idx = min(idx0 + u * gn, 64 * 256 * 256 - 1);
+        const int g = idx >> 16, n = (idx >> 8) & 255, k = idx & 255;
+        const int dir = n >> 7, pp = (n >> 1) & 63, i = k >> 4, c = k & 15, e = dir ? i : 15 - i;
+        pw1[u] = POW[((size_t)(dir * 64 + g) * 17 + e) * 64 + pp]; bb1[u] = BB[((size_t)(dir * 64 + g) * 64 + pp) * 16 + c];
+      }
+      _Pragma("unroll") for (int u = 0; u < 4; ++u) {
+        const int idx = idx0 + u * gn;
+        if (idx < 64 * 256 * 256) {
+          const float zr = pw1[u].x * bb1[u].x - pw1[u].y * bb1[u].y, zi = pw1[u].x * bb1[u].y + pw1[u].y * bb1[u].x;
+          GT[idx] = f2bf(((idx >> 8) & 1) ? zi : zr);
+        }
+      }
+    }
+    return;
+  }
+  for (int idx0 = gt; idx0 < 64 * 256 * 256; idx0 += 4 * gn) {
+    float2 pw2[4]; float cr[4], cm[4];
+    _Pragma("unroll") for (int u = 0; u < 4; ++u) {
+      const int idx = min(idx0 + u * gn, 64 * 256 * 256 - 1);
+      const int g = idx >> 16, n = (idx >> 8) & 255, k = idx & 255;
+      const int j = n >> 4, o = n & 15, dir = k >> 7, pp = (k >> 1) & 63, e = dir ? 16 - j : j + 1;
+      pw2[u] = POW[((size_t)(dir * 64 + g) * 17 + e) * 64 + pp];
+      const size_t ci = ((size_t)(dir * 64 + g) * 16 + o) * 64 + pp; cr[u] = cre[ci]; cm[u] = cim[ci];
+    }
+    _Pragma("unroll") for (int u = 0; u < 4; ++u) {
+      const int idx = idx0 + u * gn;
+      if (idx < 64 * 256 * 256) {
+        const int g = idx >> 16, n = (idx >> 8) & 255, k = idx & 255;
+        const float zr = cr[u] * pw2[u].x - cm[u] * pw2[u].y, zi = cr[u] * pw2[u].y + cm[u] * pw2[u].x;
+        MYT[((size_t)g * 256 + n) * 512 + 256 + k] = f2bf((k & 1) ? -zi : zr);
+      }
     }
   }
   for (int idx = gt; idx < 64 * 16 * 256; idx += gn) {
@@ -908,33 +1120,38 @@
   }
 }
 
-DI void s5_scan_phase(const Params& p) {
+DI void s5_scan_one(const Params& p, int b, int g, int dir, int pp) {
   char* ws = p.ws;
   const float2* POW = (const float2*)(ws + O_POW);
   const float* SL = (const float*)(ws + O_SLOC);
   bf16_t* ACAT = (bf16_t*)(ws + O_ACAT);
-  for (int gid = blockIdx.x * blockDim.x + threadIdx.x; gid < 65536; gid += gridDim.x * blockDim.x) {
-    const int pp = gid & 63, g = (gid >> 6) & 63, dir = (gid >> 12) & 1, b = gid >> 13;
-    const float2 lam = POW[((size_t)(dir * 64 + g) * 17 + 16) * 64 + pp];
-    float hr = 0.f, hi = 0.f;
-    for (int q0 = 0; q0 < 144; q0 += 16) {
-      float2 s[16];
-      _Pragma("unroll") for (int j = 0; j < 16; ++j) {
-        const int q = q0 + j;
-        const int chunk = q < 16 ? (1024 + b * 16 + (dir ? 15 - q : q)) : (b * 128 + (dir ? 127 - (q - 16) : (q - 16)));
-        s[j] = *(const float2*)(SL + ((size_t)g * NCHP + chunk) * 256 + dir * 128 + 2 * pp);
-      }
-      _Pragma("unroll") for (int j = 0; j < 16; ++j) {
-        const int q = q0 + j;
-        const int chunk = q < 16 ? (1024 + b * 16 + (dir ? 15 - q : q)) : (b * 128 + (dir ? 127 - (q - 16) : (q - 16)));
-        *(unsigned*)(ACAT + ((size_t)g * NCH + chunk) * 512 + 256 + dir * 128 + 2 * pp) = pack2(hr, hi);
-        const float nr = lam.x * hr - lam.y * hi + s[j].x, ni = lam.x * hi + lam.y * hr + s[j].y;
-        hr = nr; hi = ni;
-      }
-    }
-  }
-}
-
+  const float2 lam = POW[((size_t)(dir * 64 + g) * 17 + 16) * 64 + pp];
+  float hr = 0.f, hi = 0.f;
+  auto chunk_of = [&](int q) { return q < 16 ? (1024 + b * 16 + (dir ? 15 - q : q)) : (b * 128 + (dir ? 127 - (q - 16) : (q - 16))); };
+  auto loadb = [&](int q0, float2 (&sx)[16]) {
+    _Pragma("unroll") for (int j = 0; j < 16; ++j) sx[j] = *(const float2*)(SL + ((size_t)g * NCHP + chunk_of(q0 + j)) * 256 + dir * 128 + 2 * pp);
+  };
+  auto procb = [&](int q0, const float2 (&sx)[16]) {
+    _Pragma("unroll") for (int j = 0; j < 16; ++j) {
+      *(unsigned*)(ACAT + ((size_t)g * NCH + chunk_of(q0 + j)) * 512 + 256 + dir * 128 + 2 * pp) = pack2(hr, hi);
+      const float nr = lam.x * hr - lam.y * hi + sx[j].x, ni = lam.x * hi + lam.y * hr + sx[j].y;
+      hr = nr; hi = ni;
+    }
+  };
+  float2 sA[16], sB[16];
+  loadb(0, sA);
+  for (int q0 = 0; q0 < 144; q0 += 32) {
+    if (q0 + 16 < 144) loadb(q0 + 16, sB);
+    procb(q0, sA);
+    if (q0 + 16 >= 144) break;
+    if (q0 + 32 < 144) loadb(q0 + 32, sA);
+    procb(q0 + 16, sB);
+  }
+}
+DI void s5_scan_phase(const Params& p) {
+  for (int gid = blockIdx.x * blockDim.x + threadIdx.x; gid < 65536; gid += gridDim.x * blockDim.x)
+    s5_scan_one(p, gid >> 13, (gid >> 6) & 63, (gid >> 12) & 1, gid & 63);
+}
 
 #define XB_TMO      128
 #define XB_XCNT(j)  (256  + 64 * (j))
@@ -998,6 +1215,16 @@
     __syncthreads();
 }
 
+#define RP_GIN 1
+#define RP_OUT0 1
+#define RP_LRU 1
+#define RP_SWA 1
+#define RP_NA 1
+#define RP_S5 1
+#define RP_NORM 1
+#define RP_GLU 1
+#define RP_SYNC 0
+#define REPEAT(n) for (int rep_ = 0; rep_ < (n); ++rep_)
 constexpr int LDS_BYTES = 147456;
 
 __global__ void __launch_bounds__(512, 2) fwd_megakernel(Params p) {
@@ -1017,7 +1244,12 @@
   using pg8::Gemm;
 
   phase0(p, smem);
-  grid.sync();
+  GSYNC();
+  if (p.out == nullptr) grid.sync();
+  float* SS = (float*)(ws + O_SS);
+  const float* GS = (const float*)(ws + O_GS);
+  const float* SHW = (const float*)(ws + O_SHW);
+  bf16_t* NBW = (bf16_t*)(ws + O_NBUF);
   norm_phase(p.in[0], p.in[2], p.in[6], MOD, (bf16_t*)(ws + O_NBUF0));
   GSYNC();
   {
@@ -1025,22 +1257,28 @@
     Gemm g{(const bf16_t*)(ws + O_NBUF0), (const bf16_t*)(ws + O_WT_IN0), 1024, 1024, 1024, 72, 11, 1, 0, 0, 0};
     pg8::gemm_phase(lds, g, e);
   }
+  modfold_phase(p, smem);
+  tables_phase(p, gridDim.x == 256 ? 24 : 0);
+  if (gridDim.x == 256) transpose_range(p, smem, 16 * 44, 16 * 44 + 22 * 16 + 16 * 40 + 256, 24, 0);
+  else transpose_range(p, smem, 16 * 44, 16 * 44 + 22 * 16 + 16 * 40 + 256, 0, 0);
   GSYNC();
   lru_phase(p, smem);
   GSYNC();
   {
-    EpiOut e{p.in[0], p.in[2], p.out, HCTX, MOD + 2048};
-    Gemm g{(const bf16_t*)(ws + O_ACT0), (const bf16_t*)(ws + O_WT_OUT0), 2816, 2816, 2816, 72, 4, 1, 0, 0, 0};
+    EpiOut<true> e{p.in[0], p.in[2], p.out, HCTX, MOD + 2048, GS, NBW, SS};
+    Gemm g{(const bf16_t*)(ws + O_ACT0), (const bf16_t*)(ws + O_WT_OUT0), LW, LW, LW, 72, 4, 1, 0, 0, 0};
     pg8::gemm_phase(lds, g, e);
   }
-  GSYNC();
-  norm_phase(p.out, HCTX, p.in[18], MOD + 9 * 3072, (bf16_t*)(ws + O_NBUF));
-  GSYNC();
-  {
-    EpiL1 e{(bf16_t*)(ws + O_Q1), (bf16_t*)(ws + O_QR1), (bf16_t*)(ws + O_K1), (bf16_t*)(ws + O_G1), (const float*)(ws + O_ROPEC), (const float*)(ws + O_ROPES)};
+  {
+    constexpr int J0 = 16 * 44 + 22 * 16 + 16 * 40 + 256, J1 = J0 + 16 * 64 + 256 + 16 * 32 + 256 + 256;
+    transpose_range(p, smem, J0, J1, gridDim.x == 256 ? 32 : 0, 0);
+  }
+  GSYNC();
+  {
+    EpiL1 e{(bf16_t*)(ws + O_Q1), (bf16_t*)(ws + O_QR1), (bf16_t*)(ws + O_K1), (bf16_t*)(ws + O_G1), (const float*)(ws + O_ROPEC), (const float*)(ws + O_ROPES), SS, SHW};
     Gemm g{NBUF, (const bf16_t*)(ws + O_WT_IN1), 1024, 1024, 1024, 72, 9, 1, 0, 0, 0};
     pg8::gemm_phase(lds, g, e);
-    EpiV<4> ev{(bf16_t*)(ws + O_VTL1), (bf16_t*)(ws + O_VTC1)};
+    EpiV<4, 1280> ev{(bf16_t*)(ws + O_VTL1), (bf16_t*)(ws + O_VTC1), SS, SHW};
     Gemm gv{(const bf16_t*)(ws + O_WT_IN1) + (size_t)2304 * 1024, NBUF, 1024, 1024, 1024, 1, 72, 1, 0, 0, 256 - 136};
     pg8::gemm_phase(lds, gv, ev);
   }
@@ -1048,18 +1286,17 @@
   swa_phase(p);
   GSYNC();
   {
-    EpiOut e{p.out, HCTX, p.out, HCTX, MOD + 9 * 3072 + 2048};
+    EpiOut<true> e{p.out, HCTX, p.out, HCTX, MOD + 9 * 3072 + 2048, GS + 9 * 1024, NBW, SS + R};
     Gemm g{(const bf16_t*)(ws + O_ACT1), (const bf16_t*)(ws + O_WT_OUT1), 1024, 1024, 1024, 72, 4, 1, 0, 0, 0};
     pg8::gemm_phase(lds, g, e);
   }
-  GSYNC();
-  norm_phase(p.out, HCTX, p.in[24], MOD + 2 * 9 * 3072, (bf16_t*)(ws + O_NBUF));
-  GSYNC();
-  {
-    EpiL2 e{(bf16_t*)(ws + O_Q2), (bf16_t*)(ws + O_K2), (bf16_t*)(ws + O_G2)};
+  s5_mats_phase(p, 1, gridDim.x == 256 ? 32 : 0);
+  GSYNC();
+  {
+    EpiL2 e{(bf16_t*)(ws + O_Q2), (bf16_t*)(ws + O_K2), (bf16_t*)(ws + O_G2), SS + R, SHW + 9 * 4096};
     Gemm g{NBUF, (const bf16_t*)(ws + O_WT_IN2), 1024, 1024, 1024, 72, 12, 1, 0, 0, 0};
     pg8::gemm_phase(lds, g, e);
-    EpiV<16> ev{(bf16_t*)(ws + O_VTL2), (bf16_t*)(ws + O_VTC2)};
+    EpiV<16, 2048> ev{(bf16_t*)(ws + O_VTL2), (bf16_t*)(ws + O_VTC2), SS + R, SHW + 9 * 4096};
     Gemm gv{(const bf16_t*)(ws + O_WT_IN2) + (size_t)3072 * 1024, NBUF, 1024, 1024, 1024, 4, 72, 1, 0, 0, 256 - 96};
     pg8::gemm_phase(lds, gv, ev);
   }
@@ -1067,16 +1304,14 @@
   na_phase(p, smem);
   GSYNC();
   {
-    EpiOut e{p.out, HCTX, p.out, HCTX, MOD + 2 * 9 * 3072 + 2048};
+    EpiOut<true> e{p.out, HCTX, p.out, HCTX, MOD + 2 * 9 * 3072 + 2048, GS + 2 * 9 * 1024, NBW, SS + 2 * R};
     Gemm g{(const bf16_t*)(ws + O_ACT2), (const bf16_t*)(ws + O_WT_OUT2), 1024, 1024, 1024, 72, 4, 1, 0, 0, 0};
     pg8::gemm_phase(lds, g, e);
   }
-  GSYNC();
-  norm_phase(p.out, HCTX, p.in[30], MOD + 3 * 9 * 3072, (bf16_t*)(ws + O_NBUF));
-  s5_mats_phase(p);
-  GSYNC();
-  {
-    EpiL3In e{(bf16_t*)(ws + O_ACAT), (bf16_t*)(ws + O_G3)};
+  s5_mats_phase(p, 2, gridDim.x == 256 ? 32 : 0);
+  GSYNC();
+  {
+    EpiL3In e{(bf16_t*)(ws + O_ACAT), (bf16_t*)(ws + O_G3), SS + 2 * R, SHW + 2 * 9 * 4096};
     Gemm g{NBUF, (const bf16_t*)(ws + O_WT_IN3), 1024, 1024, 1024, 72, 8, 1, 0, 0, 0};
     pg8::gemm_phase(lds, g, e);
   }
@@ -1087,11 +1322,21 @@
     pg8::gemm_phase(lds, g, e);
   }
   GSYNC();
-  s5_scan_phase(p);
-  GSYNC();
   {
     EpiS5Y e{(bf16_t*)(ws + O_YG)};
     Gemm g{(const bf16_t*)(ws + O_ACAT), (const bf16_t*)(ws + O_MYT), 512, 512, 512, 4, 1, 64, NCH * 512, 256 * 512, 0};
+    if (gridDim.x == 256) {
+      pg8::Unit u;
+      if (pg8::next_unit(g, 0, u)) {
+        const int t_ = opaque_tid();
+        if (t_ < 256) s5_scan_one(p, 2 * u.pm + (t_ >> 7), u.pb, (t_ >> 6) & 1, t_ & 63);
+      }
+      asm volatile("s_waitcnt vmcnt(0)" ::: "memory");
+      __syncthreads();
+    } else {
+      s5_scan_phase(p);
+      GSYNC();
+    }
     pg8::gemm_phase(lds, g, e);
   }
   GSYNC();
@@ -1102,7 +1347,7 @@
   }
   GSYNC();
   {
-    EpiOut e{p.out, HCTX, p.out, HCTX, MOD + 3 * 9 * 3072 + 2048};
+    EpiOut<false> e{p.out, HCTX, p.out, HCTX, MOD + 3 * 9 * 3072 + 2048, nullptr, nullptr, nullptr};
     Gemm g{(const bf16_t*)(ws + O_ACT3), (const bf16_t*)(ws + O_WT_OUT3), 1024, 1024, 1024, 64, 4, 1, 0, 0, 0};
     pg8::gemm_phase(lds, g, e);
   }
```

Measured after the change: 1.554 ms. 1.2x faster.
